# Kernel tuning notes

Hardware: AMD Instinct MI355X
Metric: run time of the kernel (lower is better)

## Reference

```python
"""Hybrid decoder layer stack: parallel gated token mixers (short gated conv + differential attention
with T5 relative bias), memory cross-attention, product-key expert retrieval (PEER) channel mixer.

Inputs:  x (BATCH, SEQ, D_MODEL) float32, mem (BATCH, 256, D_MODEL) float32, plus parameters.
Output:  (BATCH, SEQ, D_MODEL) float32.
"""
import math
import jax, jax.numpy as jnp
from jax import lax
import numpy as np

D_MODEL = 1024
BATCH = 1
SEQ = 16384
DEPTH = 1

CONV_DIM = 1024
CONV_WIDTH = 3
DIFF_HEADS = 8
DIFF_HEAD_DIM = 64
DIFF_V_DIM = 2 * DIFF_HEAD_DIM
Q_BLOCK = 128
N_BUCKETS = 32
MAX_DISTANCE = 128
MEM_LEN = 256
CROSS_HEADS = 4
CROSS_HEAD_DIM = D_MODEL // CROSS_HEADS
PEER_HEADS = 8
N_KEYS = 128
N_EXPERTS = N_KEYS * N_KEYS
PEER_TOPK = 16
PEER_DK = 256
PEER_DK_HALF = PEER_DK // 2
PEER_CHUNK = 128

IN_SPLITS = [CONV_DIM, CONV_DIM, CONV_DIM,
             DIFF_HEADS * 2 * DIFF_HEAD_DIM,
             DIFF_HEADS * 2 * DIFF_HEAD_DIM,
             DIFF_HEADS * DIFF_V_DIM,
             D_MODEL, D_MODEL]
IN_COLS = sum(IN_SPLITS)


def rmsnorm(x, g, eps=1e-6):
    x32 = x.astype(jnp.float32)
    y = x32 * lax.rsqrt(jnp.mean(x32 * x32, axis=-1, keepdims=True) + eps)
    return (y * g.astype(jnp.float32)).astype(x.dtype)


def t5_bucket(dist):
    """Causal (unidirectional) T5 bucket of distance q-k >= 0; 32 buckets, log-spaced past 16."""
    n = jnp.maximum(dist, 0)
    max_exact = N_BUCKETS // 2
    nf = jnp.maximum(n, 1).astype(jnp.float32)
    large = max_exact + (jnp.log(nf / max_exact) / math.log(MAX_DISTANCE / max_exact)
                         * (N_BUCKETS - max_exact)).astype(jnp.int32)
    large = jnp.minimum(large, N_BUCKETS - 1)
    return jnp.where(n < max_exact, n, large)


def short_conv_mixer(b_gate, c_gate, xc, conv_w, w_out):
    """y = W_out(B * causal_depthwise_conv3(C * x)); inputs (B,S,CONV_DIM)."""
    u = c_gate * xc
    rhs = conv_w.reshape(CONV_WIDTH, 1, CONV_DIM).astype(u.dtype)
    conv = lax.conv_general_dilated(u, rhs, window_strides=(1,), padding=[(CONV_WIDTH - 1, 0)],
                                    dimension_numbers=('NWC', 'WIO', 'NWC'),
                                    feature_group_count=CONV_DIM)
    return (b_gate * conv) @ w_out


def diff_attention(q, k, v, rel_bias, lam, lam_init, subln_g):
    """q,k: (B,S,H,2,dh); v: (B,S,H,2dh). Causal differential attention swept over query blocks."""
    b, s = q.shape[0], q.shape[1]
    nb = s // Q_BLOCK
    scale = DIFF_HEAD_DIM ** -0.5
    qb = q.reshape(b, nb, Q_BLOCK, DIFF_HEADS, 2, DIFF_HEAD_DIM).swapaxes(0, 1)
    kpos = jnp.arange(s, dtype=jnp.int32)

    def block(args):
        qi, blk = args
        qpos = blk * Q_BLOCK + jnp.arange(Q_BLOCK, dtype=jnp.int32)
        rel = qpos[:, None] - kpos[None, :]
        bias = jnp.transpose(rel_bias[t5_bucket(rel)], (2, 0, 1)).astype(jnp.float32)
        logits = jnp.einsum('bqhcd,bkhcd->bhcqk', qi, k).astype(jnp.float32) * scale
        logits = logits + bias[None, :, None]
        logits = jnp.where(rel[None, None, None] >= 0, logits, -1e30)
        p = jax.nn.softmax(logits, axis=-1)
        a = p[:, :, 0] - lam * p[:, :, 1]
        return jnp.einsum('bhqk,bkhe->bqhe', a.astype(v.dtype), v)

    out = lax.map(block, (qb, jnp.arange(nb, dtype=jnp.int32)))
    out = out.swapaxes(0, 1).reshape(b, s, DIFF_HEADS, DIFF_V_DIM)
    out = rmsnorm(out, subln_g, eps=1e-5) * (1.0 - lam_init)
    return out.reshape(b, s, DIFF_HEADS * DIFF_V_DIM)


def cross_attention(h, m, w_cq, w_ckv, w_co):
    b, s, _ = h.shape
    q = (h @ w_cq).reshape(b, s, CROSS_HEADS, CROSS_HEAD_DIM)
    kv = (m @ w_ckv).reshape(b, m.shape[1], 2, CROSS_HEADS, CROSS_HEAD_DIM)
    k, v = kv[:, :, 0], kv[:, :, 1]
    logits = jnp.einsum('bshd,bmhd->bhsm', q, k).astype(jnp.float32) * (CROSS_HEAD_DIM ** -0.5)
    p = jax.nn.softmax(logits, axis=-1).astype(v.dtype)
    o = jnp.einsum('bhsm,bmhd->bshd', p, v).reshape(b, s, CROSS_HEADS * CROSS_HEAD_DIM)
    return o @ w_co


def peer_ffn(h, w_pq, sub_keys, peer_u, peer_v):
    """Product-key retrieval of single-neuron experts; h: (B,S,D)."""
    b, s, d = h.shape
    hf = h.reshape(b * s // PEER_CHUNK, PEER_CHUNK, d)

    def chunk(hc):
        q = (hc @ w_pq).reshape(PEER_CHUNK, PEER_HEADS, 2, PEER_DK_HALF)
        sc = jnp.einsum('thcd,chnd->thcn', q, sub_keys).astype(jnp.float32)
        vals, idx = lax.top_k(sc, PEER_TOPK)
        cand = vals[:, :, 0, :, None] + vals[:, :, 1, None, :]
        cand_idx = idx[:, :, 0, :, None] * N_KEYS + idx[:, :, 1, None, :]
        top_s, top_c = lax.top_k(cand.reshape(PEER_CHUNK, PEER_HEADS, PEER_TOPK * PEER_TOPK), PEER_TOPK)
        experts = jnp.take_along_axis(
            cand_idx.reshape(PEER_CHUNK, PEER_HEADS, PEER_TOPK * PEER_TOPK), top_c, axis=-1)
        g = jax.nn.softmax(top_s, axis=-1)
        ue = peer_u[experts]
        ve = peer_v[experts]
        act = jax.nn.gelu(jnp.einsum('td,thkd->thk', hc, ue).astype(jnp.float32), approximate=False)
        return jnp.einsum('thk,thkd->td', (g * act).astype(ve.dtype), ve)

    return lax.map(chunk, hf).reshape(b, s, d)


def setup_inputs(seed: int = 0) -> dict:
    key = jax.random.key(seed)
    ks = jax.random.split(key, 32)
    f32 = jnp.float32
    D = D_MODEL

    def nrm(k, shape, scale):
        return jax.random.normal(k, shape, f32) * scale

    def gain(k, shape):
        return 1.0 + 0.02 * jax.random.normal(k, shape, f32)

    return {
        "x": nrm(ks[0], (BATCH, SEQ, D), 1.0),
        "mem": nrm(ks[1], (BATCH, MEM_LEN, D), 1.0),
        "norm_mix_g": gain(ks[2], (DEPTH, D)),
        "w_in": nrm(ks[3], (DEPTH, D, IN_COLS), D ** -0.5),
        "conv_w": nrm(ks[4], (DEPTH, CONV_WIDTH, CONV_DIM), CONV_WIDTH ** -0.5),
        "w_conv_out": nrm(ks[5], (DEPTH, CONV_DIM, D), CONV_DIM ** -0.5),
        "lambda_q1": nrm(ks[6], (DEPTH, DIFF_HEAD_DIM), 0.1),
        "lambda_k1": nrm(ks[7], (DEPTH, DIFF_HEAD_DIM), 0.1),
        "lambda_q2": nrm(ks[8], (DEPTH, DIFF_HEAD_DIM), 0.1),
        "lambda_k2": nrm(ks[9], (DEPTH, DIFF_HEAD_DIM), 0.1),
        "subln_g": gain(ks[10], (DEPTH, DIFF_V_DIM)),
        "w_attn_out": nrm(ks[11], (DEPTH, DIFF_HEADS * DIFF_V_DIM, D), (DIFF_HEADS * DIFF_V_DIM) ** -0.5),
        "w_mix_out": nrm(ks[12], (DEPTH, D, D), D ** -0.5),
        "rel_bias": nrm(ks[13], (N_BUCKETS, DIFF_HEADS), 0.5),
        "norm_cross_g": gain(ks[14], (DEPTH, D)),
        "norm_mem_g": gain(ks[15], (DEPTH, D)),
        "w_cq": nrm(ks[16], (DEPTH, D, CROSS_HEADS * CROSS_HEAD_DIM), D ** -0.5),
        "w_ckv": nrm(ks[17], (DEPTH, D, 2 * CROSS_HEADS * CROSS_HEAD_DIM), D ** -0.5),
        "w_co": nrm(ks[18], (DEPTH, CROSS_HEADS * CROSS_HEAD_DIM, D), (CROSS_HEADS * CROSS_HEAD_DIM) ** -0.5),
        "norm_ffn_g": gain(ks[19], (DEPTH, D)),
        "w_pq": nrm(ks[20], (DEPTH, D, PEER_HEADS * PEER_DK), D ** -0.5),
        "sub_keys": nrm(ks[21], (DEPTH, 2, PEER_HEADS, N_KEYS, PEER_DK_HALF), PEER_DK_HALF ** -0.5),
        "peer_u": nrm(ks[22], (DEPTH, N_EXPERTS, D), D ** -0.5),
        "peer_v": nrm(ks[23], (DEPTH, N_EXPERTS, D), D ** -0.5),
        "final_g": gain(ks[24], (D,)),
    }


def reference(x, mem, norm_mix_g, w_in, conv_w, w_conv_out, lambda_q1, lambda_k1, lambda_q2, lambda_k2,
              subln_g, w_attn_out, w_mix_out, rel_bias, norm_cross_g, norm_mem_g, w_cq, w_ckv, w_co,
              norm_ffn_g, w_pq, sub_keys, peer_u, peer_v, final_g):
    b, s, _ = x.shape
    split_points = list(np.cumsum(IN_SPLITS)[:-1])
    for l in range(DEPTH):
        h = rmsnorm(x, norm_mix_g[l])
        proj = h @ w_in[l]
        cb, cc, cx, q, k, v, gc, ga = jnp.split(proj, split_points, axis=-1)
        y_conv = short_conv_mixer(cb, cc, cx, conv_w[l], w_conv_out[l])
        lam_init = 0.8 - 0.6 * math.exp(-0.3 * l)
        lam = (jnp.exp(jnp.sum(lambda_q1[l] * lambda_k1[l]).astype(jnp.float32))
               - jnp.exp(jnp.sum(lambda_q2[l] * lambda_k2[l]).astype(jnp.float32)) + lam_init)
        q = q.reshape(b, s, DIFF_HEADS, 2, DIFF_HEAD_DIM)
        k = k.reshape(b, s, DIFF_HEADS, 2, DIFF_HEAD_DIM)
        v = v.reshape(b, s, DIFF_HEADS, DIFF_V_DIM)
        y_attn = diff_attention(q, k, v, rel_bias, lam, lam_init, subln_g[l]) @ w_attn_out[l]
        merged = jax.nn.sigmoid(gc) * y_conv + jax.nn.sigmoid(ga) * y_attn
        x = x + merged @ w_mix_out[l]
        hc = rmsnorm(x, norm_cross_g[l])
        m = rmsnorm(mem, norm_mem_g[l])
        x = x + cross_attention(hc, m, w_cq[l], w_ckv[l], w_co[l])
        hf = rmsnorm(x, norm_ffn_g[l])
        x = x + peer_ffn(hf, w_pq[l], sub_keys[l], peer_u[l], peer_v[l])
    return rmsnorm(x, final_g)
```

## Files before the change

kernel.hip:

```cpp
#include <hip/hip_runtime.h>
#include <math.h>
#include <cstdio>
#include <cstdint>
namespace pg8 {
#define PG8_LAS __attribute__((address_space(3)))
typedef unsigned short bf16_t;
typedef short bf16x8 __attribute__((ext_vector_type(8)));
typedef float f32x4 __attribute__((ext_vector_type(4)));
typedef unsigned u32x4 __attribute__((ext_vector_type(4)));
constexpr int BM = 256, BK = 64, HALF = 128, HTB = HALF * BK * 2  , STAGE_BYTES = 8 * HTB, NXCD = 8, WGM = 8;

__host__ __device__ __forceinline__ int lds_byte(int r, int c) { const int st = (r >> 4) * 2 + (c >> 5), rr = r & 15, cc = c & 31, ob = rr * 64 + cc * 2; return st * 1024 + (ob ^ (((ob >> 9) & 1) << 5)); }
__host__ __device__ __forceinline__ void stage_rc(int b, int& R, int& C) { const int st = b / 1024, sb = b % 1024, swz = sb ^ (((sb >> 9) & 1) << 5); R = (st >> 1) * 16 + swz / 64; C = (st & 1) * 32 + (swz % 64) / 2; }
__host__ __device__ __forceinline__ int perm32(int rho) { const int n = rho >> 4, i = rho & 15; return 8 * (i >> 2) + 4 * n + (i & 3); }

struct Unit { int pm, pn; };
struct Gemm { const bf16_t* A; const bf16_t* Bt; int M, N, K, lda, ldb; };
struct Split { int ksplit; long long dA2, dB2; };

struct StaticOrder {
    int nM, nN, nwg, G, c;
    __host__ __device__ void init(int M, int N, int G_, int c_) { nM = M / BM; nN = N / BM; nwg = nM * nN; G = G_; c = c_; }
    __host__ __device__ bool next(int i, Unit& u) const {
        const long L = (long)i * G + c; if (L >= nwg) return false;
        int wgid = (int)L; { const int q = nwg / NXCD, r = nwg % NXCD, xcd = wgid % NXCD, off = wgid / NXCD; wgid = (xcd < r ? xcd * (q + 1) : r * (q + 1) + (xcd - r) * q) + off; }
        const int nig = WGM * nN, gid = wgid / nig, fm = gid * WGM, gsz = (nM - fm) < WGM ? (nM - fm) : WGM;
        u.pm = fm + ((wgid % nig) % gsz); u.pn = (wgid % nig) / gsz; return true;
    }
    __device__ __forceinline__ void a_ready(const Unit&) const {}
    __device__ __forceinline__ void done(const Unit&) const {}
};

typedef float f32x2 __attribute__((ext_vector_type(2)));
typedef __bf16 bf16x2v __attribute__((ext_vector_type(2)));
__device__ __forceinline__ unsigned cvt_pk_bf16(float lo, float hi) { const f32x2 v = {lo, hi}; const bf16x2v b = __builtin_convertvector(v, bf16x2v); return __builtin_bit_cast(unsigned, b); }
template <class E, class = void> struct HasPrefetch { static constexpr bool value = false; };
template <class E> struct HasPrefetch<E, decltype((void)&E::prefetch)> { static constexpr bool value = true; };
template <class Epi, class Sched, bool ALIGN_EPI = false, bool SP2 = false, bool SPLIT = false>
__device__ __forceinline__ void gemm_phase(int wv, PG8_LAS unsigned char* lds, const Gemm g, const Sched& S, const Epi& E, const Split sp = Split{0, 0, 0}) {
    int tid_; asm volatile("v_mbcnt_lo_u32_b32 %0, -1, 0\n\tv_mbcnt_hi_u32_b32 %0, -1, %0" : "=v"(tid_)); tid_ += wv * 64;
    const int tid = tid_, wid = __builtin_amdgcn_readfirstlane(tid >> 6), lane = tid & 63, wr = wid >> 2, wc = wid & 3, fr = lane & 15, fq = lane >> 4;
    const int K = g.K, nt = K / BK;
    unsigned voffA[2], voffB[2];
#pragma unroll
    for (int i = 0; i < 2; ++i) { int R, C; stage_rc(tid * 16 + i * 8192, R, C); const int Rb = Epi::PERM ? ((R & ~31) + perm32(R & 31)) : R;
        voffA[i] = (unsigned)(R * g.lda + C) * 2u; voffB[i] = (unsigned)(Rb * g.ldb + C) * 2u; }
    const size_t kstep = (size_t)(BK * 2);
    const size_t hstepA = (size_t)HALF * g.lda * 2, hstepB = (size_t)HALF * g.ldb * 2;
    const size_t tstepA = 2 * hstepA, tstepB = 2 * hstepB;
    const unsigned ldsw = (unsigned)wid * 1024u;
    const int aoff = lds_byte(wr * 64 + fr, fq * 8), boff = lds_byte(wc * 32 + fr, fq * 8);
#define PG8_SA(b, h) (((b) * 2 + (h)) * HTB)
#define PG8_SB(b, h) ((4 + (b) * 2 + (h)) * HTB)
#define PG8_STAGE(bufoff, gbase, voff) do { _Pragma("unroll") for (int _i = 0; _i < 2; ++_i) \
        __builtin_amdgcn_global_load_lds((const unsigned*)((const char*)(gbase) + (voff)[_i]), (PG8_LAS unsigned*)(lds + (bufoff) + ldsw + _i * 8192), 16, 0, 0); } while (0)
#define PG8_LDA(dst, b, h) do { _Pragma("unroll") for (int m = 0; m < 4; ++m) _Pragma("unroll") for (int k = 0; k < 2; ++k) dst[m][k] = *(const PG8_LAS bf16x8*)(lds + PG8_SA(b, h) + aoff + m * 2048 + k * 1024); } while (0)
#define PG8_LDB(dst, b, h) do { _Pragma("unroll") for (int n = 0; n < 2; ++n) _Pragma("unroll") for (int k = 0; k < 2; ++k) dst[n][k] = *(const PG8_LAS bf16x8*)(lds + PG8_SB(b, h) + boff + n * 2048 + k * 1024); } while (0)
#define PG8_MMA(ai, bj, At, Bt) do { __builtin_amdgcn_s_setprio(1); _Pragma("unroll") for (int m = 0; m < 4; ++m) _Pragma("unroll") for (int n = 0; n < 2; ++n) _Pragma("unroll") for (int k = 0; k < 2; ++k) \
        acc[ai][bj][m][n] = __builtin_amdgcn_mfma_f32_16x16x32_bf16(Bt[n][k], At[m][k], acc[ai][bj][m][n], 0, 0, 0); __builtin_amdgcn_s_setprio(0); } while (0)
#define PG8_WAIT_V(n) asm volatile("s_waitcnt vmcnt(" #n ")" ::: "memory")
#define PG8_WAIT_L(n) asm volatile("s_waitcnt lgkmcnt(" #n ")" ::: "memory")
#define PG8_BAR __builtin_amdgcn_s_barrier()
#define PG8_SCHED __builtin_amdgcn_sched_barrier(0)
    Unit cur, nxt; int ui = 0;
    if (!S.next(0, cur)) return;
    f32x4 acc[2][2][4][2];
#pragma unroll
    for (int a = 0; a < 2; ++a)
#pragma unroll
        for (int b = 0; b < 2; ++b)
#pragma unroll
            for (int m = 0; m < 4; ++m)
#pragma unroll
                for (int n = 0; n < 2; ++n) acc[a][b][m][n] = (f32x4){0.f, 0.f, 0.f, 0.f};
    bf16x8 At[4][2], B0[2][2], B1[2][2];
    const char* cA = (const char*)g.A + (size_t)cur.pm * tstepA; const char* cB = (const char*)g.Bt + (size_t)cur.pn * tstepB;
    S.a_ready(cur);
    if constexpr (HasPrefetch<Epi>::value) E.prefetch(cur, lds, wid);
    if constexpr (SP2) {
        PG8_STAGE(PG8_SB(0, 0), cB, voffB); PG8_STAGE(PG8_SB(0, 1), cB + hstepB, voffB); PG8_STAGE(PG8_SA(0, 0), cA, voffA); PG8_STAGE(PG8_SA(0, 1), cA + hstepA, voffA);
        if (wr == 1) PG8_BAR;
        PG8_WAIT_V(2); PG8_BAR;
        PG8_STAGE(PG8_SB(1, 0), cB + kstep, voffB); PG8_STAGE(PG8_SA(1, 0), cA + kstep, voffA); PG8_STAGE(PG8_SB(1, 1), cB + hstepB + kstep, voffB);
        PG8_WAIT_V(6); PG8_BAR;
    } else {
        PG8_STAGE(PG8_SB(0, 0), cB, voffB); PG8_STAGE(PG8_SA(0, 0), cA, voffA); PG8_STAGE(PG8_SB(0, 1), cB + hstepB, voffB); PG8_STAGE(PG8_SA(0, 1), cA + hstepA, voffA);
        if (wr == 1) PG8_BAR;
        PG8_WAIT_V(4); PG8_BAR;
        PG8_STAGE(PG8_SB(1, 0), cB + kstep, voffB); PG8_STAGE(PG8_SA(1, 0), cA + kstep, voffA); PG8_STAGE(PG8_SB(1, 1), cB + hstepB + kstep, voffB);
        PG8_WAIT_V(6); PG8_BAR;
    }
    for (;;) {
        const bool has_next = S.next(ui + 1, nxt);
        const char* nA = has_next ? (const char*)g.A + (size_t)nxt.pm * tstepA : cA; const char* nB = has_next ? (const char*)g.Bt + (size_t)nxt.pn * tstepB : cB;
        for (int t = 0; t < nt; t += 2) {
            const bool last = (t == nt - 2);
            long long oa1 = 0, oa2 = 0, ob2 = 0;
            if constexpr (SPLIT) { if (t == sp.ksplit) E.mid(acc, cur, wr, wc, fr, fq);
                if (t >= sp.ksplit) oa1 = sp.dA2; if (t + 2 >= sp.ksplit) { oa2 = sp.dA2; ob2 = sp.dB2; } }
            const char* a1 = cA + (size_t)(t + 1) * kstep + oa1;
            const char* a2 = last ? nA : cA + (size_t)(t + 2) * kstep + oa2; const char* b2 = last ? nB : cB + (size_t)(t + 2) * kstep + ob2;
            const char* a3 = a2 + kstep; const char* b3 = b2 + kstep;
            if (last && has_next) S.a_ready(nxt);
            if constexpr (SP2) {
            PG8_LDB(B0, 0, 0); PG8_LDB(B1, 0, 1); PG8_SCHED; PG8_LDA(At, 0, 0); PG8_STAGE(PG8_SA(1, 1), a1 + hstepA, voffA);
            PG8_WAIT_V(8); PG8_WAIT_L(0); PG8_BAR; PG8_MMA(0, 0, At, B0); PG8_MMA(0, 1, At, B1); PG8_BAR; PG8_SCHED;
            PG8_LDA(At, 0, 1); PG8_STAGE(PG8_SB(0, 0), b2, voffB); PG8_STAGE(PG8_SB(0, 1), b2 + hstepB, voffB); PG8_STAGE(PG8_SA(0, 0), a2, voffA);
            PG8_WAIT_V(8); PG8_WAIT_L(0); PG8_BAR; PG8_MMA(1, 0, At, B0); PG8_MMA(1, 1, At, B1); PG8_BAR; PG8_SCHED;
            PG8_LDB(B0, 1, 0); PG8_LDB(B1, 1, 1); PG8_SCHED; PG8_LDA(At, 1, 0); PG8_STAGE(PG8_SA(0, 1), a2 + hstepA, voffA);
            PG8_WAIT_V(8); PG8_WAIT_L(0); PG8_BAR; PG8_MMA(0, 0, At, B0); PG8_MMA(0, 1, At, B1); PG8_BAR; PG8_SCHED;
            PG8_LDA(At, 1, 1); PG8_STAGE(PG8_SB(1, 0), b3, voffB); PG8_STAGE(PG8_SB(1, 1), b3 + hstepB, voffB); PG8_STAGE(PG8_SA(1, 0), a3, voffA);
            PG8_WAIT_V(8); PG8_WAIT_L(0); PG8_BAR; PG8_MMA(1, 0, At, B0); PG8_MMA(1, 1, At, B1); PG8_BAR; PG8_SCHED;
            } else {
            PG8_LDB(B0, 0, 0); PG8_SCHED; PG8_LDA(At, 0, 0); PG8_STAGE(PG8_SA(1, 1), a1 + hstepA, voffA);
            PG8_WAIT_L(8); PG8_BAR; PG8_WAIT_L(0); PG8_MMA(0, 0, At, B0); PG8_BAR; PG8_SCHED;
            PG8_LDB(B1, 0, 1); PG8_STAGE(PG8_SB(0, 0), b2, voffB);
            PG8_BAR; PG8_WAIT_L(0); PG8_MMA(0, 1, At, B1); PG8_BAR;
            PG8_LDA(At, 0, 1); PG8_STAGE(PG8_SA(0, 0), a2, voffA);
            PG8_BAR; PG8_WAIT_L(0); PG8_MMA(1, 0, At, B0); PG8_BAR; PG8_SCHED;
            PG8_STAGE(PG8_SB(0, 1), b2 + hstepB, voffB);
            PG8_WAIT_V(6); PG8_BAR; PG8_MMA(1, 1, At, B1); PG8_BAR;
            PG8_LDB(B0, 1, 0); PG8_SCHED; PG8_LDA(At, 1, 0); PG8_STAGE(PG8_SA(0, 1), a2 + hstepA, voffA);
            PG8_WAIT_L(8); PG8_BAR; PG8_WAIT_L(0); PG8_MMA(0, 0, At, B0); PG8_BAR; PG8_SCHED;
            PG8_LDB(B1, 1, 1); PG8_STAGE(PG8_SB(1, 0), b3, voffB);
            PG8_BAR; PG8_WAIT_L(0); PG8_MMA(0, 1, At, B1); PG8_BAR;
            PG8_LDA(At, 1, 1); PG8_STAGE(PG8_SA(1, 0), a3, voffA);
            PG8_BAR; PG8_WAIT_L(0); PG8_MMA(1, 0, At, B0); PG8_BAR; PG8_SCHED;
            PG8_STAGE(PG8_SB(1, 1), b3 + hstepB, voffB);
            PG8_WAIT_V(6); PG8_BAR; PG8_MMA(1, 1, At, B1); PG8_BAR;
            }
        }
        if constexpr (ALIGN_EPI) { if (wr == 0) PG8_BAR; }
        if constexpr (!Epi::AFTER_DRAIN) { E(acc, cur, wr, wc, fr, fq); S.done(cur); }
        if (!has_next) break;
#pragma unroll
        for (int a = 0; a < 2; ++a)
#pragma unroll
            for (int b = 0; b < 2; ++b)
#pragma unroll
                for (int m = 0; m < 4; ++m)
#pragma unroll
                    for (int n = 0; n < 2; ++n) acc[a][b][m][n] = (f32x4){0.f, 0.f, 0.f, 0.f};
        cur = nxt; cA = nA; cB = nB; ++ui;
        if constexpr (HasPrefetch<Epi>::value) E.prefetch(cur, lds, wid);
        if constexpr (ALIGN_EPI) { if (wr == 1) PG8_BAR; }
    }
    PG8_WAIT_V(0);
    if constexpr (!ALIGN_EPI) { if (wr == 0) PG8_BAR; }
    PG8_BAR;
    if constexpr (Epi::AFTER_DRAIN) { E.fused(acc, cur, wr, wc, fr, fq, lds, wid, lane); S.done(cur); }
#undef PG8_SA
#undef PG8_SB
#undef PG8_STAGE
#undef PG8_LDA
#undef PG8_LDB
#undef PG8_MMA
#undef PG8_WAIT_V
#undef PG8_WAIT_L
#undef PG8_BAR
#undef PG8_SCHED
}
}


constexpr int S = 16384, D = 1024, NCOLS = 8192, MEMN = 256;
typedef unsigned short bf16;
typedef float f32x4 __attribute__((ext_vector_type(4)));
typedef unsigned u32x4 __attribute__((ext_vector_type(4)));
typedef unsigned u32x2 __attribute__((ext_vector_type(2)));
__device__ __forceinline__ void st16wt(void* p, u32x4 v) { asm volatile("global_store_dwordx4 %0, %1, off sc1\n\ts_nop 1" :: "v"(p), "v"(v) : "memory"); }
#define LAS __attribute__((address_space(3)))

__device__ const unsigned char T5_BUCKET[128] = {0, 1, 2, 3, 4, 5, 6, 7, 8, 9, 10, 11, 12, 13, 14, 15, 16, 16, 16, 17, 17, 18, 18, 18, 19, 19, 19, 20, 20, 20, 20, 21, 21, 21, 21, 22, 22, 22, 22, 22, 23, 23, 23, 23, 23, 23, 24, 24, 24, 24, 24, 24, 25, 25, 25, 25, 25, 25, 25, 26, 26, 26, 26, 26, 26, 26, 26, 27, 27, 27, 27, 27, 27, 27, 27, 27, 27, 28, 28, 28, 28, 28, 28, 28, 28, 28, 28, 29, 29, 29, 29, 29, 29, 29, 29, 29, 29, 29, 29, 30, 30, 30, 30, 30, 30, 30, 30, 30, 30, 30, 30, 30, 30, 31, 31, 31, 31, 31, 31, 31, 31, 31, 31, 31, 31, 31, 31, 31};

constexpr size_t MiB = 1u << 20;
constexpr size_t WS_CTL = 0, WS_KMAX = 32768  , WS_RSTD0 = 512 * 1024;
constexpr size_t WS_WT_IN = 1 * MiB, WS_WT_CONV = 17 * MiB, WS_WT_ATTN = 19 * MiB, WS_WT_MIX = 21 * MiB, WS_WT_CQ = 23 * MiB, WS_WT_CO = 25 * MiB, WS_WT_PQ = 27 * MiB;
constexpr size_t WS_SUBK = 31 * MiB, WS_KV = 32 * MiB, WS_SS1 = 34 * MiB, WS_SS2 = 35 * MiB;
constexpr size_t WS_TOPK = 36 * MiB  , WS_PU = 196 * MiB  , WS_PV = 228 * MiB  ;
constexpr size_t WS_WQK = 23 * MiB  , WS_VW = 212 * MiB  ;
constexpr size_t WS_BTAB = 640 * 1024  ;
constexpr size_t WS_PQS = 52 * MiB  , WS_KS = 132 * MiB  ;
constexpr size_t WS_A0 = 36 * MiB, WS_A1 = 68 * MiB, WS_A2 = 100 * MiB, WS_A3 = 132 * MiB, WS_A4 = 164 * MiB, WS_A5 = 196 * MiB, WS_A6 = 228 * MiB, WS_END = 260 * MiB;

__device__ __forceinline__ float wave_sum(float v) {
#pragma unroll
    for (int o = 1; o < 64; o <<= 1) v += __shfl_xor(v, o);
    return v;
}
__device__ __forceinline__ float wave_max(float v) {
#pragma unroll
    for (int o = 1; o < 64; o <<= 1) v = fmaxf(v, __shfl_xor(v, o));
    return v;
}
__device__ __forceinline__ int opaque_tid(int wv) { int t; asm volatile("v_mbcnt_lo_u32_b32 %0, -1, 0\n\tv_mbcnt_hi_u32_b32 %0, -1, %0" : "=v"(t)); return t + wv * 64; }
__device__ __forceinline__ unsigned f2bf(float f) { unsigned u = __builtin_bit_cast(unsigned, f); return (u + 0x7fffu + ((u >> 16) & 1u)) >> 16; }
__device__ __forceinline__ unsigned pk2(float lo, float hi) { return pg8::cvt_pk_bf16(lo, hi); }
__device__ __forceinline__ float bflo(unsigned w) { return __builtin_bit_cast(float, w << 16); }
__device__ __forceinline__ float bfhi(unsigned w) { return __builtin_bit_cast(float, w & 0xffff0000u); }
__device__ __forceinline__ float sigmoidf_(float x) { return __builtin_amdgcn_rcpf(1.0f + __builtin_amdgcn_exp2f(x * -1.4426950408889634f)); }

struct Args { const float* in[25]; float* out; unsigned char* ws; int ph_lo, ph_hi; };
enum { I_X = 0, I_MEM, I_NORM_MIX_G, I_W_IN, I_CONV_W, I_W_CONV_OUT, I_LQ1, I_LK1, I_LQ2, I_LK2, I_SUBLN_G, I_W_ATTN_OUT, I_W_MIX_OUT, I_REL_BIAS, I_NORM_CROSS_G, I_NORM_MEM_G,
       I_W_CQ, I_W_CKV, I_W_CO, I_NORM_FFN_G, I_W_PQ, I_SUB_KEYS, I_PEER_U, I_PEER_V, I_FINAL_G };

namespace pg8 {
template <int CTRL> __device__ __forceinline__ float dppf(float x) { return __builtin_bit_cast(float, __builtin_amdgcn_mov_dpp(__builtin_bit_cast(int, x), CTRL, 0xf, 0xf, true)); }
__device__ __forceinline__ float row16_max(float v) { v = fmaxf(v, dppf<0xB1>(v)); v = fmaxf(v, dppf<0x4E>(v)); v = fmaxf(v, dppf<0x141>(v)); return fmaxf(v, dppf<0x140>(v)); }
__device__ __forceinline__ float xrow16_max(float x) {
    auto s = __builtin_amdgcn_permlane16_swap(__float_as_uint(x), __float_as_uint(x), false, false); x = fmaxf(__uint_as_float(s[0]), __uint_as_float(s[1]));
    auto t = __builtin_amdgcn_permlane32_swap(__float_as_uint(x), __float_as_uint(x), false, false); return fmaxf(__uint_as_float(t[0]), __uint_as_float(t[1])); }
__device__ __forceinline__ float xrow16_sum(float x) {
    auto s = __builtin_amdgcn_permlane16_swap(__float_as_uint(x), __float_as_uint(x), false, false); x = __uint_as_float(s[0]) + __uint_as_float(s[1]);
    auto t = __builtin_amdgcn_permlane32_swap(__float_as_uint(x), __float_as_uint(x), false, false); return __uint_as_float(t[0]) + __uint_as_float(t[1]); }
__device__ __forceinline__ u32x4 pack8(const f32x4& v0, const f32x4& v1) { u32x4 w; w.x = cvt_pk_bf16(v0[0], v0[1]); w.y = cvt_pk_bf16(v0[2], v0[3]); w.z = cvt_pk_bf16(v1[0], v1[1]); w.w = cvt_pk_bf16(v1[2], v1[3]); return w; }
struct EpiProj {
    static constexpr bool PERM = true, AFTER_DRAIN = false;
    const float* rstd_g; bf16_t *CB, *U, *Q, *K, *V, *SGC, *SGA; float qscale; unsigned* KMAX; PG8_LAS float* rl;
    __device__ __forceinline__ void prefetch(const Unit& u, PG8_LAS unsigned char* lds, int wid) const {
        if (wid == 0) { int ln; asm volatile("v_mbcnt_lo_u32_b32 %0, -1, 0\n\tv_mbcnt_hi_u32_b32 %0, -1, %0" : "=v"(ln));
            __builtin_amdgcn_global_load_lds((const unsigned*)(rstd_g + u.pm * BM + ln * 4), (PG8_LAS unsigned*)rl, 16, 0, 0); }
    }
    __device__ __forceinline__ void operator()(const f32x4 (&acc)[2][2][4][2], const Unit& u, int wr, int wc, int fr0, int fq) const {
        int fr = fr0; asm volatile("" : "+v"(fr));
        const int row0 = u.pm * BM + wr * 64 + fr, pn = u.pn, colw = wc * 32 + 8 * fq;
        const PG8_LAS float* rstd = rl - u.pm * BM;
        if (pn >= 4 && pn < 12) {
            const int col = 128 * (pn - 4) + colw;
#pragma unroll
            for (int ai = 0; ai < 2; ++ai)
#pragma unroll
                for (int m = 0; m < 4; ++m) { const int row = row0 + ai * HALF + m * 16; const float rs = rstd[row], r2 = rs * rs;
                    const f32x4 v0 = acc[ai][0][m][0] * acc[ai][1][m][0] * r2, v1 = acc[ai][0][m][1] * acc[ai][1][m][1] * r2;
                    *(u32x4*)(U + (size_t)row * 1024 + col) = pack8(v0, v1); }
            return;
        }
        bf16_t* base; int cbase; float sc = 1.f; bool gate = false;
        if (pn < 4) { base = CB; cbase = pn * 256; }
        else if (pn < 16) { base = Q; cbase = (pn - 12) * 256; sc = qscale; }
        else if (pn < 20) { base = K; cbase = (pn - 16) * 256; }
        else if (pn < 24) { base = V; cbase = (pn - 20) * 256; }
        else if (pn < 28) { base = SGC; cbase = (pn - 24) * 256; gate = true; }
        else { base = SGA; cbase = (pn - 28) * 256; gate = true; }
#pragma unroll
        for (int ai = 0; ai < 2; ++ai)
#pragma unroll
            for (int m = 0; m < 4; ++m) { const int row = row0 + ai * HALF + m * 16; const float rs = rstd[row] * sc;
#pragma unroll
                for (int bj = 0; bj < 2; ++bj) { f32x4 v0 = acc[ai][bj][m][0] * rs, v1 = acc[ai][bj][m][1] * rs;
                    if (gate) {
#pragma unroll
                        for (int e = 0; e < 4; ++e) { v0[e] = sigmoidf_(v0[e]); v1[e] = sigmoidf_(v1[e]); } }
                    *(u32x4*)(base + (size_t)row * 1024 + cbase + bj * HALF + colw) = pack8(v0, v1); } }
        if (pn >= 16 && pn < 20) {
            float mx[2] = {0.f, 0.f};
#pragma unroll
            for (int ai = 0; ai < 2; ++ai)
#pragma unroll
                for (int m = 0; m < 4; ++m) { const float rs = rstd[row0 + ai * HALF + m * 16];
#pragma unroll
                    for (int bj = 0; bj < 2; ++bj) { const f32x4 v0 = acc[ai][bj][m][0] * rs, v1 = acc[ai][bj][m][1] * rs;
                        const float s = xrow16_sum(((v0[0] * v0[0] + v0[1] * v0[1]) + (v0[2] * v0[2] + v0[3] * v0[3])) + ((v1[0] * v1[0] + v1[1] * v1[1]) + (v1[2] * v1[2] + v1[3] * v1[3])));
                        mx[bj] = fmaxf(mx[bj], s); } }
#pragma unroll
            for (int bj = 0; bj < 2; ++bj) { float v = mx[bj];
                v = row16_max(v);
                if (fr == 0 && fq == 0) atomicMax(KMAX + (((pn - 16) * 2 + bj) * 2 + (wc >> 1)) * 2 + (wc & 1), __float_as_uint(v)); }
        }
    }
};
struct EpiGateT {
    static constexpr bool PERM = true, AFTER_DRAIN = false;
    const bf16_t* SG; float* T;
    __device__ __forceinline__ void operator()(const f32x4 (&acc)[2][2][4][2], const Unit& u, int wr, int wc, int fr0, int fq) const {
        int fr = fr0; asm volatile("" : "+v"(fr));
        const int row0 = u.pm * BM + wr * 64 + fr, col0 = u.pn * BM + wc * 32 + 8 * fq;
#pragma unroll
        for (int ai = 0; ai < 2; ++ai)
#pragma unroll
            for (int m = 0; m < 4; ++m) { const size_t off = (size_t)(row0 + ai * HALF + m * 16) * 1024 + col0;
#pragma unroll
                for (int bj = 0; bj < 2; ++bj) { const u32x4 g = *(const u32x4*)(SG + off + bj * HALF);
                    f32x4 g0 = {bflo(g.x), bfhi(g.x), bflo(g.y), bfhi(g.y)}, g1 = {bflo(g.z), bfhi(g.z), bflo(g.w), bfhi(g.w)};
                    *(f32x4*)(T + off + bj * HALF) = g0 * acc[ai][bj][m][0]; *(f32x4*)(T + off + bj * HALF + 4) = g1 * acc[ai][bj][m][1]; } }
    }
};
struct EpiMerge {
    static constexpr bool PERM = true, AFTER_DRAIN = false;
    const float* T; const bf16_t* SG; bf16_t* O;
    __device__ __forceinline__ void operator()(const f32x4 (&acc)[2][2][4][2], const Unit& u, int wr, int wc, int fr0, int fq) const {
        int fr = fr0; asm volatile("" : "+v"(fr));
        const int row0 = u.pm * BM + wr * 64 + fr, col0 = u.pn * BM + wc * 32 + 8 * fq;
#pragma unroll
        for (int ai = 0; ai < 2; ++ai)
#pragma unroll
            for (int m = 0; m < 4; ++m) { const size_t off = (size_t)(row0 + ai * HALF + m * 16) * 1024 + col0;
#pragma unroll
                for (int bj = 0; bj < 2; ++bj) { const u32x4 g = *(const u32x4*)(SG + off + bj * HALF);
                    f32x4 g0 = {bflo(g.x), bfhi(g.x), bflo(g.y), bfhi(g.y)}, g1 = {bflo(g.z), bfhi(g.z), bflo(g.w), bfhi(g.w)};
                    const f32x4 t0 = *(const f32x4*)(T + off + bj * HALF), t1 = *(const f32x4*)(T + off + bj * HALF + 4);
                    *(u32x4*)(O + off + bj * HALF) = pack8(t0 + g0 * acc[ai][bj][m][0], t1 + g1 * acc[ai][bj][m][1]); } }
    }
};
struct EpiMergeK {
    static constexpr bool PERM = true, AFTER_DRAIN = false;
    const bf16_t* SGc; const bf16_t* SGa; bf16_t* O;
    __device__ __forceinline__ void mid(f32x4 (&acc)[2][2][4][2], const Unit& u, int wr, int wc, int fr0, int fq) const {
        int fr = fr0; asm volatile("" : "+v"(fr));
        const int row0 = u.pm * BM + wr * 64 + fr, col0 = u.pn * BM + wc * 32 + 8 * fq;
#pragma unroll
        for (int ai = 0; ai < 2; ++ai)
#pragma unroll
            for (int m = 0; m < 4; ++m) { const size_t off = (size_t)(row0 + ai * HALF + m * 16) * 1024 + col0;
#pragma unroll
                for (int bj = 0; bj < 2; ++bj) { const u32x4 c = *(const u32x4*)(SGc + off + bj * HALF), g = *(const u32x4*)(SGa + off + bj * HALF);
                    const f32x4 c0 = {bflo(c.x), bfhi(c.x), bflo(c.y), bfhi(c.y)}, c1 = {bflo(c.z), bfhi(c.z), bflo(c.w), bfhi(c.w)};
                    f32x4 g0 = {bflo(g.x), bfhi(g.x), bflo(g.y), bfhi(g.y)}, g1 = {bflo(g.z), bfhi(g.z), bflo(g.w), bfhi(g.w)};
#pragma unroll
                    for (int e = 0; e < 4; ++e) { g0[e] = c0[e] * __builtin_amdgcn_rcpf(fmaxf(g0[e], 1e-20f)); g1[e] = c1[e] * __builtin_amdgcn_rcpf(fmaxf(g1[e], 1e-20f)); }
                    acc[ai][bj][m][0] *= g0; acc[ai][bj][m][1] *= g1; } }
    }
    __device__ __forceinline__ void operator()(const f32x4 (&acc)[2][2][4][2], const Unit& u, int wr, int wc, int fr0, int fq) const {
        int fr = fr0; asm volatile("" : "+v"(fr));
        const int row0 = u.pm * BM + wr * 64 + fr, col0 = u.pn * BM + wc * 32 + 8 * fq;
#pragma unroll
        for (int ai = 0; ai < 2; ++ai)
#pragma unroll
            for (int m = 0; m < 4; ++m) { const size_t off = (size_t)(row0 + ai * HALF + m * 16) * 1024 + col0;
#pragma unroll
                for (int bj = 0; bj < 2; ++bj) { const u32x4 g = *(const u32x4*)(SGa + off + bj * HALF);
                    f32x4 g0 = {bflo(g.x), bfhi(g.x), bflo(g.y), bfhi(g.y)}, g1 = {bflo(g.z), bfhi(g.z), bflo(g.w), bfhi(g.w)};
#pragma unroll
                    for (int e = 0; e < 4; ++e) { g0[e] = fmaxf(g0[e], 1e-20f); g1[e] = fmaxf(g1[e], 1e-20f); }
                    st16wt(O + off + bj * HALF, pack8(g0 * acc[ai][bj][m][0], g1 * acc[ai][bj][m][1])); } }
    }
};
struct EpiResid {
    static constexpr bool PERM = true, AFTER_DRAIN = false;
    const float* R; bf16_t* XB; float* SS;
    __device__ __forceinline__ void operator()(const f32x4 (&acc)[2][2][4][2], const Unit& u, int wr, int wc, int fr0, int fq) const {
        int fr = fr0; asm volatile("" : "+v"(fr));
        const int row0 = u.pm * BM + wr * 64 + fr, col0 = u.pn * BM + wc * 32 + 8 * fq;
#pragma unroll
        for (int ai = 0; ai < 2; ++ai)
#pragma unroll
            for (int m = 0; m < 4; ++m) { const int row = row0 + ai * HALF + m * 16; const size_t off = (size_t)row * 1024 + col0; float ss = 0.f;
#pragma unroll
                for (int bj = 0; bj < 2; ++bj) {
                    const f32x4 x0 = *(const f32x4*)(R + off + bj * HALF) + acc[ai][bj][m][0], x1 = *(const f32x4*)(R + off + bj * HALF + 4) + acc[ai][bj][m][1];
                    st16wt(XB + off + bj * HALF, pack8(x0, x1));
                    ss += (x0[0] * x0[0] + x0[1] * x0[1]) + (x0[2] * x0[2] + x0[3] * x0[3]) + (x1[0] * x1[0] + x1[1] * x1[1]) + (x1[2] * x1[2] + x1[3] * x1[3]); }
                ss = xrow16_sum(ss);
                if (fq == 0) SS[(size_t)row * 16 + u.pn * 4 + wc] = ss; }
    }
};
struct EpiResidB {
    static constexpr bool PERM = true, AFTER_DRAIN = false;
    bf16_t* XB; float* SS;
    __device__ __forceinline__ void operator()(const f32x4 (&acc)[2][2][4][2], const Unit& u, int wr, int wc, int fr0, int fq) const {
        int fr = fr0; asm volatile("" : "+v"(fr));
        const int row0 = u.pm * BM + wr * 64 + fr, col0 = u.pn * BM + wc * 32 + 8 * fq;
#pragma unroll
        for (int ai = 0; ai < 2; ++ai)
#pragma unroll
            for (int m = 0; m < 4; ++m) { const int row = row0 + ai * HALF + m * 16; const size_t off = (size_t)row * 1024 + col0; float ss = 0.f;
#pragma unroll
                for (int bj = 0; bj < 2; ++bj) { const u32x4 g = *(const u32x4*)(XB + off + bj * HALF);
                    const f32x4 r0 = {bflo(g.x), bfhi(g.x), bflo(g.y), bfhi(g.y)}, r1 = {bflo(g.z), bfhi(g.z), bflo(g.w), bfhi(g.w)};
                    const f32x4 x0 = r0 + acc[ai][bj][m][0], x1 = r1 + acc[ai][bj][m][1];
                    st16wt(XB + off + bj * HALF, pack8(x0, x1));
                    ss += (x0[0] * x0[0] + x0[1] * x0[1]) + (x0[2] * x0[2] + x0[3] * x0[3]) + (x1[0] * x1[0] + x1[1] * x1[1]) + (x1[2] * x1[2] + x1[3] * x1[3]); }
                ss = xrow16_sum(ss);
                if (fq == 0) SS[(size_t)row * 16 + u.pn * 4 + wc] = ss; }
    }
};
struct EpiRowScale {
    static constexpr bool PERM = true, AFTER_DRAIN = false;
    const float* SS; bf16_t* O; int ldc; float sc;
    __device__ __forceinline__ void operator()(const f32x4 (&acc)[2][2][4][2], const Unit& u, int wr, int wc, int fr0, int fq) const {
        int fr = fr0; asm volatile("" : "+v"(fr));
        const int row0 = u.pm * BM + wr * 64 + fr, col0 = u.pn * BM + wc * 32 + 8 * fq;
#pragma unroll
        for (int ai = 0; ai < 2; ++ai)
#pragma unroll
            for (int m = 0; m < 4; ++m) { const int row = row0 + ai * HALF + m * 16;
                const f32x4* sp = (const f32x4*)(SS + (size_t)row * 16); const f32x4 s4 = (sp[0] + sp[1]) + (sp[2] + sp[3]);
                const float rs = sc / sqrtf(((s4[0] + s4[1]) + (s4[2] + s4[3])) * (1.0f / 1024.0f) + 1e-6f);
#pragma unroll
                for (int bj = 0; bj < 2; ++bj) *(u32x4*)(O + (size_t)row * ldc + col0 + bj * HALF) = pack8(acc[ai][bj][m][0] * rs, acc[ai][bj][m][1] * rs); }
    }
};

__device__ __forceinline__ unsigned f2ord(float f) { const unsigned u = __builtin_bit_cast(unsigned, f); return u ^ ((unsigned)((int)u >> 31) | 0x80000000u); }
__device__ __forceinline__ float ord2f(unsigned k) { const unsigned u = (k & 0x80000000u) ? (k ^ 0x80000000u) : ~k; return __builtin_bit_cast(float, u); }
#define PG8_CSWAP(a, b) do { const unsigned hi_ = (a) > (b) ? (a) : (b), lo_ = (a) > (b) ? (b) : (a); (a) = hi_; (b) = lo_; } while (0)
__device__ __forceinline__ void sort16_desc(unsigned (&k)[16]) {
#pragma unroll
    for (int sz = 2; sz <= 16; sz <<= 1)
#pragma unroll
        for (int st = sz >> 1; st > 0; st >>= 1)
#pragma unroll
            for (int i = 0; i < 16; ++i) { const int l = i ^ st; if (l > i) { if ((i & sz) == 0) PG8_CSWAP(k[i], k[l]); else PG8_CSWAP(k[l], k[i]); } }
}
__device__ __forceinline__ void merge16_desc(unsigned (&a)[16], const unsigned (&b)[16]) {
#pragma unroll
    for (int i = 0; i < 16; ++i) a[i] = a[i] > b[15 - i] ? a[i] : b[15 - i];
#pragma unroll
    for (int st = 8; st > 0; st >>= 1)
#pragma unroll
        for (int i = 0; i < 16; ++i) { const int l = i ^ st; if (l > i) PG8_CSWAP(a[i], a[l]); }
}
struct EpiKeys {
    static constexpr bool PERM = true, AFTER_DRAIN = false;
    const float* SS; unsigned* KS;
    __device__ __forceinline__ void operator()(const f32x4 (&acc)[2][2][4][2], const Unit& u, int wr, int wc, int fr0, int fq) const {
        int fr = fr0; asm volatile("" : "+v"(fr));
#pragma unroll
        for (int ai = 0; ai < 2; ++ai)
#pragma unroll
            for (int m = 0; m < 4; ++m) { const int row = ai * HALF + wr * 64 + m * 16 + fr;
                const f32x4* sp = (const f32x4*)(SS + (size_t)(u.pm * BM + row) * 16); const f32x4 s4 = (sp[0] + sp[1]) + (sp[2] + sp[3]);
                const float rs = 1.0f / sqrtf(((s4[0] + s4[1]) + (s4[2] + s4[3])) * (1.0f / 1024.0f) + 1e-6f);
#pragma unroll
                for (int bj = 0; bj < 2; ++bj)
#pragma unroll
                    for (int n = 0; n < 2; ++n) { const int cw = wc * 32 + 8 * fq + 4 * n; u32x4 k;
#pragma unroll
                        for (int e = 0; e < 4; ++e) k[e] = (f2ord(acc[ai][bj][m][n][e] * rs) & ~0x7Fu) | (unsigned)(127 - (cw + e));
                        *(u32x4*)(KS + row * 256 + bj * HALF + cw) = k; } }
    }
};
__device__ __forceinline__ void topk_from_keys(int tid, const unsigned* KS, unsigned* TOPK, int tok0, int h) {
#pragma unroll 1
    for (int ai = 0; ai < 2; ++ai) {
        const int j = tid & 1, rl = (tid >> 1) & 127, c = tid >> 8;
        const unsigned* src = KS + (ai * 128 + rl) * 256 + c * 128 + j * 64;
        unsigned best[16], cur[16];
        { const u32x4 a0 = *(const u32x4*)src, a1 = *(const u32x4*)(src + 4), a2 = *(const u32x4*)(src + 8), a3 = *(const u32x4*)(src + 12);
#pragma unroll
          for (int e = 0; e < 4; ++e) { best[e] = a0[e]; best[4 + e] = a1[e]; best[8 + e] = a2[e]; best[12 + e] = a3[e]; } }
        sort16_desc(best);
#pragma unroll 1
        for (int gq = 1; gq < 4; ++gq) {
            const u32x4 a0 = *(const u32x4*)(src + gq * 16), a1 = *(const u32x4*)(src + gq * 16 + 4), a2 = *(const u32x4*)(src + gq * 16 + 8), a3 = *(const u32x4*)(src + gq * 16 + 12);
#pragma unroll
            for (int e = 0; e < 4; ++e) { cur[e] = a0[e]; cur[4 + e] = a1[e]; cur[8 + e] = a2[e]; cur[12 + e] = a3[e]; }
            sort16_desc(cur); merge16_desc(best, cur); }
#pragma unroll
        for (int i = 0; i < 16; ++i) cur[i] = (unsigned)__shfl_xor((int)best[i], 1);
        merge16_desc(best, cur);
        unsigned* dst = TOPK + ((size_t)(tok0 + ai * 128 + rl) * 8 + h) * 32 + c * 16 + j * 8;
        u32x4 w0, w1;
        if (j == 0) { w0 = (u32x4){best[0], best[1], best[2], best[3]}; w1 = (u32x4){best[4], best[5], best[6], best[7]}; }
        else { w0 = (u32x4){best[8], best[9], best[10], best[11]}; w1 = (u32x4){best[12], best[13], best[14], best[15]}; }
        st16wt(dst, w0); st16wt(dst + 4, w1);
    }
}
struct EpiKeysTopk {
    static constexpr bool PERM = true, AFTER_DRAIN = true;
    const float* SS; unsigned* TOPK;
    __device__ __forceinline__ void fused(f32x4 (&acc)[2][2][4][2], const Unit& u, int wr, int wc, int fr0, int fq, PG8_LAS unsigned char* lds, int wid, int lane) const {
        int fr = fr0; asm volatile("" : "+v"(fr));
        const int tid = wid * 64 + lane;
#pragma unroll
        for (int ai = 0; ai < 2; ++ai) {
#pragma unroll
            for (int m = 0; m < 4; ++m) { const int lr = wr * 64 + m * 16 + fr;
                const f32x4* sp = (const f32x4*)(SS + (size_t)(u.pm * BM + ai * HALF + lr) * 16); const f32x4 s4 = (sp[0] + sp[1]) + (sp[2] + sp[3]);
                const float rs = 1.0f / sqrtf(((s4[0] + s4[1]) + (s4[2] + s4[3])) * (1.0f / 1024.0f) + 1e-6f);
#pragma unroll
                for (int bj = 0; bj < 2; ++bj)
#pragma unroll
                    for (int n = 0; n < 2; ++n) { const int cw = wc * 32 + 8 * fq + 4 * n, col = bj * HALF + cw; u32x4 k;
#pragma unroll
                        for (int e = 0; e < 4; ++e) k[e] = (f2ord(acc[ai][bj][m][n][e] * rs) & ~0x7Fu) | (unsigned)(127 - (cw + e));
                        *(PG8_LAS u32x4*)(lds + lr * 1024 + (((col >> 2) ^ ((2 * lr + ((col >> 6) & 1)) & 15)) << 4)) = k; } }
            asm volatile("s_waitcnt lgkmcnt(0)\n\ts_barrier" ::: "memory");
            { const int j = tid & 1, rl = (tid >> 1) & 127, c = tid >> 8, sw = (2 * rl + j) & 15;
              const PG8_LAS unsigned char* src = lds + rl * 1024 + (2 * c + j) * 256;
              unsigned best[16], cur[16];
              u32x4 kk[16];
#pragma unroll
              for (int q = 0; q < 16; ++q) kk[q] = *(const PG8_LAS u32x4*)(src + ((q ^ sw) << 4));
#pragma unroll
              for (int e = 0; e < 4; ++e) { best[e] = kk[0][e]; best[4 + e] = kk[1][e]; best[8 + e] = kk[2][e]; best[12 + e] = kk[3][e]; }
              sort16_desc(best);
#pragma unroll
              for (int gq = 1; gq < 4; ++gq) {
#pragma unroll
                  for (int e = 0; e < 4; ++e) { cur[e] = kk[4 * gq][e]; cur[4 + e] = kk[4 * gq + 1][e]; cur[8 + e] = kk[4 * gq + 2][e]; cur[12 + e] = kk[4 * gq + 3][e]; }
                  sort16_desc(cur); merge16_desc(best, cur); }
#pragma unroll
              for (int i = 0; i < 16; ++i) cur[i] = (unsigned)__shfl_xor((int)best[i], 1);
              merge16_desc(best, cur);
              unsigned* dst = TOPK + ((size_t)(u.pm * BM + ai * HALF + rl) * 8 + u.pn) * 32 + c * 16 + j * 8;
              u32x4 w0, w1;
              if (j == 0) { w0 = (u32x4){best[0], best[1], best[2], best[3]}; w1 = (u32x4){best[4], best[5], best[6], best[7]}; }
              else { w0 = (u32x4){best[8], best[9], best[10], best[11]}; w1 = (u32x4){best[12], best[13], best[14], best[15]}; }
              st16wt(dst, w0); st16wt(dst + 4, w1); }
            asm volatile("s_waitcnt lgkmcnt(0)\n\ts_barrier" ::: "memory");
        }
    }
};
struct EpiSoftmaxP {
    static constexpr bool PERM = true, AFTER_DRAIN = true;
    bf16_t* P; PG8_LAS float* lrow;
    __device__ __forceinline__ void fused(f32x4 (&acc)[2][2][4][2], const Unit& u, int wr, int wc, int fr0, int fq, PG8_LAS unsigned char* lds, int wid, int lane) const {
        int fr = fr0; asm volatile("" : "+v"(fr));
        PG8_LAS float* MX = (PG8_LAS float*)lds; PG8_LAS float* SM = MX + 1024;
#pragma unroll
        for (int ai = 0; ai < 2; ++ai)
#pragma unroll
            for (int m = 0; m < 4; ++m) { float mx = -INFINITY;
#pragma unroll
                for (int bj = 0; bj < 2; ++bj)
#pragma unroll
                    for (int n = 0; n < 2; ++n)
#pragma unroll
                        for (int e = 0; e < 4; ++e) mx = fmaxf(mx, acc[ai][bj][m][n][e]);
                mx = xrow16_max(mx);
                if (fq == 0) MX[(ai * HALF + wr * 64 + m * 16 + fr) * 4 + wc] = mx; }
        asm volatile("s_waitcnt lgkmcnt(0)\n\ts_barrier" ::: "memory");
#pragma unroll
        for (int ai = 0; ai < 2; ++ai)
#pragma unroll
            for (int m = 0; m < 4; ++m) { const int row = ai * HALF + wr * 64 + m * 16 + fr;
                const f32x4 m4 = *(const PG8_LAS f32x4*)(MX + row * 4); const float rm = fmaxf(fmaxf(m4[0], m4[1]), fmaxf(m4[2], m4[3])); float s = 0.f;
#pragma unroll
                for (int bj = 0; bj < 2; ++bj) { f32x4 p0, p1;
#pragma unroll
                    for (int e = 0; e < 4; ++e) { p0[e] = __builtin_amdgcn_exp2f(acc[ai][bj][m][0][e] - rm); p1[e] = __builtin_amdgcn_exp2f(acc[ai][bj][m][1][e] - rm); }
                    s += ((p0[0] + p0[1]) + (p0[2] + p0[3])) + ((p1[0] + p1[1]) + (p1[2] + p1[3]));
                    *(u32x4*)(P + (size_t)row * 256 + bj * HALF + wc * 32 + 8 * fq) = pack8(p0, p1); }
                s = xrow16_sum(s);
                if (fq == 0) SM[row * 4 + wc] = s; }
        asm volatile("s_waitcnt lgkmcnt(0)\n\ts_barrier" ::: "memory");
        const int tid = wid * 64 + lane;
        if (tid < 256) { const f32x4 s4 = *(const PG8_LAS f32x4*)(SM + tid * 4); lrow[tid] = (s4[0] + s4[1]) + (s4[2] + s4[3]); }
    }
};
struct EpiSoftmaxFull {
    static constexpr bool PERM = true, AFTER_DRAIN = true;
    const float* SS; bf16_t* P; float sc;
    __device__ __forceinline__ void fused(f32x4 (&acc)[2][2][4][2], const Unit& u, int wr, int wc, int fr0, int fq, PG8_LAS unsigned char* lds, int wid, int lane) const {
        int fr = fr0; asm volatile("" : "+v"(fr));
        PG8_LAS float* MX = (PG8_LAS float*)lds; PG8_LAS float* SM = MX + 1024;
#pragma unroll
        for (int ai = 0; ai < 2; ++ai)
#pragma unroll
            for (int m = 0; m < 4; ++m) { const int lr = ai * HALF + wr * 64 + m * 16 + fr, row = u.pm * BM + lr; float mx = -INFINITY;
                const f32x4* sp = (const f32x4*)(SS + (size_t)row * 16); const f32x4 s4 = (sp[0] + sp[1]) + (sp[2] + sp[3]);
                const float rs = sc / sqrtf(((s4[0] + s4[1]) + (s4[2] + s4[3])) * (1.0f / 1024.0f) + 1e-6f);
#pragma unroll
                for (int bj = 0; bj < 2; ++bj)
#pragma unroll
                    for (int n = 0; n < 2; ++n) { acc[ai][bj][m][n] *= rs;
#pragma unroll
                        for (int e = 0; e < 4; ++e) mx = fmaxf(mx, acc[ai][bj][m][n][e]); }
                mx = xrow16_max(mx);
                if (fq == 0) MX[lr * 4 + wc] = mx; }
        asm volatile("s_waitcnt lgkmcnt(0)\n\ts_barrier" ::: "memory");
#pragma unroll
        for (int ai = 0; ai < 2; ++ai)
#pragma unroll
            for (int m = 0; m < 4; ++m) { const int lr = ai * HALF + wr * 64 + m * 16 + fr;
                const f32x4 m4 = *(const PG8_LAS f32x4*)(MX + lr * 4); const float rm = fmaxf(fmaxf(m4[0], m4[1]), fmaxf(m4[2], m4[3])); float s = 0.f;
#pragma unroll
                for (int bj = 0; bj < 2; ++bj)
#pragma unroll
                    for (int n = 0; n < 2; ++n) {
#pragma unroll
                        for (int e = 0; e < 4; ++e) acc[ai][bj][m][n][e] = __builtin_amdgcn_exp2f(acc[ai][bj][m][n][e] - rm);
                        s += (acc[ai][bj][m][n][0] + acc[ai][bj][m][n][1]) + (acc[ai][bj][m][n][2] + acc[ai][bj][m][n][3]); }
                s = xrow16_sum(s);
                if (fq == 0) SM[lr * 4 + wc] = s; }
        asm volatile("s_waitcnt lgkmcnt(0)\n\ts_barrier" ::: "memory");
#pragma unroll
        for (int ai = 0; ai < 2; ++ai)
#pragma unroll
            for (int m = 0; m < 4; ++m) { const int lr = ai * HALF + wr * 64 + m * 16 + fr;
                const f32x4 s4 = *(const PG8_LAS f32x4*)(SM + lr * 4); const float inv = 1.0f / ((s4[0] + s4[1]) + (s4[2] + s4[3]));
#pragma unroll
                for (int bj = 0; bj < 2; ++bj)
                    st16wt(P + (size_t)(u.pm * BM + lr) * 1024 + u.pn * BM + bj * HALF + wc * 32 + 8 * fq, pack8(acc[ai][bj][m][0] * inv, acc[ai][bj][m][1] * inv)); }
    }
};
struct EpiCO {
    static constexpr bool PERM = true, AFTER_DRAIN = false;
    bf16_t* O; const PG8_LAS float* lrow;
    __device__ __forceinline__ void operator()(const f32x4 (&acc)[2][2][4][2], const Unit& u, int wr, int wc, int fr0, int fq) const {
        int fr = fr0; asm volatile("" : "+v"(fr));
#pragma unroll
        for (int ai = 0; ai < 2; ++ai)
#pragma unroll
            for (int m = 0; m < 4; ++m) { const int row = ai * HALF + wr * 64 + m * 16 + fr; const float inv = 1.0f / lrow[row];
#pragma unroll
                for (int bj = 0; bj < 2; ++bj) *(u32x4*)(O + (size_t)row * 1024 + bj * HALF + wc * 32 + 8 * fq) = pack8(acc[ai][bj][m][0] * inv, acc[ai][bj][m][1] * inv); }
    }
};
struct OneUnit {
    int pm, pn;
    __device__ __forceinline__ bool next(int i, Unit& u) const { if (i) return false; u.pm = pm; u.pn = pn; return true; }
    __device__ __forceinline__ void a_ready(const Unit&) const {}
    __device__ __forceinline__ void done(const Unit&) const {}
};
}

__device__ __forceinline__ int win_src_col(int n) {
    if (n < 1024 || n >= 3072) return n;
    const int t = (n - 1024) >> 8, j = (n - 1024) & 255;
    return j < 128 ? 1024 + 128 * t + j : 2048 + 128 * t + (j - 128);
}
__device__ __forceinline__ void p0_prologue(int wv, const Args& a, LAS unsigned char* lds, int blk, int G) {
    const int tid = opaque_tid(wv), lane = tid & 63, wave = tid >> 6;
    unsigned char* ws = a.ws;
    LAS float* tl = (LAS float*)lds;
    {
        f32x4 cur[8], nxt[8]; const float* gcur = nullptr; const float* gnxt = nullptr;
#define P0_DECODE(job, W, ldw, nb, kb, Wt, gain, perm) do { \
            if ((job) < 512) { W = a.in[I_W_IN]; ldw = NCOLS; kb = (job) >> 5; nb = (job) & 31; Wt = (bf16*)(ws + WS_WT_IN); gain = a.in[I_NORM_MIX_G]; perm = true; } \
            else { const int mat = ((job) - 512) >> 6, idx = ((job) - 512) & 63; kb = idx >> 2; nb = idx & 3; ldw = 1024; gain = nullptr; perm = false; \
                if (mat == 0) { W = a.in[I_W_CONV_OUT]; Wt = (bf16*)(ws + WS_WT_CONV); } \
                else if (mat == 1) { W = a.in[I_W_ATTN_OUT]; Wt = (bf16*)(ws + WS_WT_ATTN); } \
                else if (mat == 2) { W = a.in[I_W_MIX_OUT]; Wt = (bf16*)(ws + WS_WT_MIX); } \
                else { W = a.in[I_W_CO]; Wt = (bf16*)(ws + WS_WT_CO); } } } while (0)
#define P0_LOAD(dst, gv, job) do { const float* W; int ldw, nb, kb; bf16* Wt; const float* gain; bool perm; P0_DECODE(job, W, ldw, nb, kb, Wt, gain, perm); (void)Wt; \
            const int k0 = kb * 64, c = tid & 63, nd0 = nb * 256 + 64 * (c >> 4), ns0 = (perm ? win_src_col(nd0) : nd0) + 4 * (c & 15); gv = gain ? gain + k0 : nullptr; \
            _Pragma("unroll") for (int i = 0; i < 8; ++i) dst[i] = *(const f32x4*)(W + (size_t)(k0 + (tid >> 6) + 8 * i) * ldw + ns0); } while (0)
        if (blk < 768) P0_LOAD(cur, gcur, blk);
        for (int job = blk; job < 768; job += G) {
            if (job + G < 768) P0_LOAD(nxt, gnxt, job + G);
#pragma unroll
            for (int i = 0; i < 8; ++i) { const int kk = (tid >> 6) + 8 * i, c = tid & 63; const float gk = gcur ? gcur[kk] : 1.0f; LAS float* d = tl + kk * 257 + 4 * c;
                d[0] = cur[i][0] * gk; d[1] = cur[i][1] * gk; d[2] = cur[i][2] * gk; d[3] = cur[i][3] * gk; }
            __syncthreads();
            { const float* W; int ldw, nb, kb; bf16* Wt; const float* gain; bool perm; P0_DECODE(job, W, ldw, nb, kb, Wt, gain, perm); (void)W; (void)ldw; (void)gain; (void)perm;
#pragma unroll
              for (int r = 0; r < 4; ++r) { const int idx = tid + 512 * r, nn = idx >> 3, kq = idx & 7; const LAS float* s = tl + (kq * 8) * 257 + nn;
                  u32x4 o; o.x = pk2(s[0], s[257]); o.y = pk2(s[2 * 257], s[3 * 257]); o.z = pk2(s[4 * 257], s[5 * 257]); o.w = pk2(s[6 * 257], s[7 * 257]);
                  st16wt(Wt + (size_t)(nb * 256 + nn) * 1024 + kb * 64 + kq * 8, o); } }
            __syncthreads();
#pragma unroll
            for (int i = 0; i < 8; ++i) cur[i] = nxt[i];
            gcur = gnxt;
        }
#undef P0_DECODE
#undef P0_LOAD
    }
    { const float* x = a.in[I_X]; bf16* XB = (bf16*)(ws + WS_A0); float* rstd0 = (float*)(ws + WS_RSTD0);
      f32x4 v[4], w4[4]; int row = blk * 8 + wave;
#define P0_XLOAD(dst, r) do { const f32x4* xr = (const f32x4*)(x + (size_t)(r) * D) + 2 * lane; dst[0] = xr[0]; dst[1] = xr[1]; dst[2] = xr[128]; dst[3] = xr[129]; } while (0)
      if (row < S) P0_XLOAD(v, row);
      for (; row < S; row += G * 8) {
          if (row + G * 8 < S) P0_XLOAD(w4, row + G * 8);
          float s = 0.f;
#pragma unroll
          for (int j = 0; j < 4; ++j) s += (v[j][0] * v[j][0] + v[j][1] * v[j][1]) + (v[j][2] * v[j][2] + v[j][3] * v[j][3]);
          s = wave_sum(s);
          if (lane == 0) rstd0[row] = 1.0f / sqrtf(s * (1.0f / D) + 1e-6f);
          bf16* o = XB + (size_t)row * D + 8 * lane;
#pragma unroll
          for (int j = 0; j < 2; ++j) { u32x4 w; w.x = pk2(v[2 * j][0], v[2 * j][1]); w.y = pk2(v[2 * j][2], v[2 * j][3]); w.z = pk2(v[2 * j + 1][0], v[2 * j + 1][1]); w.w = pk2(v[2 * j + 1][2], v[2 * j + 1][3]);
              st16wt(o + 512 * j, w); }
#pragma unroll
          for (int j = 0; j < 4; ++j) v[j] = w4[j];
      }
#undef P0_XLOAD
    }
    { typedef short bf16x8_t __attribute__((ext_vector_type(8))); typedef float f32x16_t __attribute__((ext_vector_type(16)));
      LAS bf16* mnb = (LAS bf16*)lds;
      LAS float* red = (LAS float*)(lds + 32 * 1032 * 2);
      const float* mem = a.in[I_MEM]; const float* g = a.in[I_NORM_MEM_G]; const float* Wc = a.in[I_W_CKV]; bf16* KC = (bf16*)(ws + WS_KV); bf16* VC = KC + 4 * 256 * 256;
      const int r32 = lane & 31, kg = lane >> 5;
      for (int wb = blk; wb < 256; wb += G) {
          const int m0 = (wb >> 5) * 32, n0 = (wb & 31) * 64;
          __syncthreads();
#pragma unroll
          for (int r = 0; r < 4; ++r) { const int rr = wave * 4 + r; const f32x4* mr = (const f32x4*)(mem + (size_t)(m0 + rr) * D) + lane; f32x4 v[4]; float s = 0.f;
#pragma unroll
              for (int j = 0; j < 4; ++j) { v[j] = mr[64 * j]; s += (v[j][0] * v[j][0] + v[j][1] * v[j][1]) + (v[j][2] * v[j][2] + v[j][3] * v[j][3]); }
              s = wave_sum(s); const float rs = 1.0f / sqrtf(s * (1.0f / D) + 1e-6f);
#pragma unroll
              for (int j = 0; j < 4; ++j) { const f32x4 gg = ((const f32x4*)g)[lane + 64 * j]; const f32x4 y = v[j] * rs * gg; u32x2 w; w.x = pk2(y[0], y[1]); w.y = pk2(y[2], y[3]);
                  *(LAS u32x2*)(mnb + rr * 1032 + 4 * (lane + 64 * j)) = w; } }
          __syncthreads();
          const int it = wave & 1, kq = wave >> 1, ncol = n0 + 32 * it + r32;
          f32x16_t acc;
#pragma unroll
          for (int r = 0; r < 16; ++r) acc[r] = 0.f;
#pragma unroll 1
          for (int half = 0; half < 2; ++half) {
              float wv_[8][8];
#pragma unroll
              for (int s = 0; s < 8; ++s)
#pragma unroll
                  for (int j = 0; j < 8; ++j) wv_[s][j] = Wc[(size_t)(256 * kq + 128 * half + 16 * s + 8 * kg + j) * 2048 + ncol];
#pragma unroll
              for (int s = 0; s < 8; ++s) {
                  u32x4 bw; bw.x = pk2(wv_[s][0], wv_[s][1]); bw.y = pk2(wv_[s][2], wv_[s][3]); bw.z = pk2(wv_[s][4], wv_[s][5]); bw.w = pk2(wv_[s][6], wv_[s][7]);
                  const bf16x8_t af = *(const LAS bf16x8_t*)(mnb + r32 * 1032 + 256 * kq + 128 * half + 16 * s + 8 * kg);
                  acc = __builtin_amdgcn_mfma_f32_32x32x16_bf16(af, __builtin_bit_cast(bf16x8_t, bw), acc, 0, 0, 0); }
          }
#pragma unroll
          for (int r = 0; r < 16; ++r) red[((it * 4 + kq) * 16 + r) * 64 + lane] = acc[r];
          __syncthreads();
          if (kq == 0) {
#pragma unroll
              for (int r = 0; r < 16; ++r) acc[r] = (red[((it * 4 + 0) * 16 + r) * 64 + lane] + red[((it * 4 + 1) * 16 + r) * 64 + lane]) + (red[((it * 4 + 2) * 16 + r) * 64 + lane] + red[((it * 4 + 3) * 16 + r) * 64 + lane]);
              if (ncol < 1024) {
#pragma unroll
                  for (int r = 0; r < 16; ++r) KC[((size_t)(ncol >> 8) * 256 + (m0 + (r & 3) + 8 * (r >> 2) + 4 * kg)) * 256 + (ncol & 255)] = (bf16)f2bf(acc[r]);
              } else {
#pragma unroll
                  for (int r = 0; r < 16; ++r) VC[((size_t)((ncol - 1024) >> 8) * 256 + (m0 + (r & 3) + 8 * (r >> 2) + 4 * kg)) * 256 + (ncol & 255)] = (bf16)f2bf(acc[r]);
              }
          }
      }
      __syncthreads(); }
    { typedef short bf16x8_t __attribute__((ext_vector_type(8))); typedef float f32x16_t __attribute__((ext_vector_type(16)));
      const float* sk = a.in[I_SUB_KEYS]; const float* wpq = a.in[I_W_PQ]; const float* gf = a.in[I_NORM_FFN_G]; bf16* WT = (bf16*)(ws + WS_WT_PQ);
      const int r32 = lane & 31, kg = lane >> 5;
      for (int item = blk * 8 + wave; item < 2048; item += G * 8) {
          const int hc = item >> 7, h = hc >> 1, c = hc & 1, kt = (item >> 2) & 31, nt = item & 3;
          const float* ap = wpq + (size_t)(kt * 32 + r32) * 2048 + hc * 128 + 8 * kg;
          const float* bp = sk + ((size_t)((c * 8 + h) * 128 + nt * 32 + r32)) * 128 + 8 * kg;
          const float gk = gf[kt * 32 + r32];
          f32x4 av[8][2], bv[8][2];
#pragma unroll
          for (int s = 0; s < 8; ++s) { av[s][0] = *(const f32x4*)(ap + 16 * s); av[s][1] = *(const f32x4*)(ap + 16 * s + 4); bv[s][0] = *(const f32x4*)(bp + 16 * s); bv[s][1] = *(const f32x4*)(bp + 16 * s + 4); }
          f32x16_t acc;
#pragma unroll
          for (int r = 0; r < 16; ++r) acc[r] = 0.f;
#pragma unroll
          for (int s = 0; s < 8; ++s) {
              const f32x4 a0 = av[s][0] * gk, a1 = av[s][1] * gk;
              u32x4 aw, bw; aw.x = pk2(a0[0], a0[1]); aw.y = pk2(a0[2], a0[3]); aw.z = pk2(a1[0], a1[1]); aw.w = pk2(a1[2], a1[3]);
              bw.x = pk2(bv[s][0][0], bv[s][0][1]); bw.y = pk2(bv[s][0][2], bv[s][0][3]); bw.z = pk2(bv[s][1][0], bv[s][1][1]); bw.w = pk2(bv[s][1][2], bv[s][1][3]);
              acc = __builtin_amdgcn_mfma_f32_32x32x16_bf16(__builtin_bit_cast(bf16x8_t, aw), __builtin_bit_cast(bf16x8_t, bw), acc, 0, 0, 0); }
          bf16* dst = WT + (size_t)(hc * 128 + nt * 32 + r32) * 1024 + kt * 32 + 4 * kg;
#pragma unroll
          for (int q = 0; q < 4; ++q) { u32x2 w; w.x = pk2(acc[4 * q], acc[4 * q + 1]); w.y = pk2(acc[4 * q + 2], acc[4 * q + 3]); *(u32x2*)(dst + 8 * q) = w; }
      } }
    if (blk == 0) { float* BT = (float*)(ws + WS_BTAB); const float* rb = a.in[I_REL_BIAS];
        for (int i = tid; i < 8 * 132; i += 512) { const int h = i / 132, j = i - h * 132; float v = 0.f;
            if (j < 129) { const int b = j < 128 ? (int)T5_BUCKET[j] : 31; v = (rb[b * 8 + h] - rb[31 * 8 + h]) * 1.4426950408889634f; }
            else if (j == 129) { float m = -INFINITY; for (int b = 0; b < 32; ++b) m = fmaxf(m, rb[b * 8 + h] * 1.4426950408889634f); v = m; }
            else if (j == 130) v = rb[31 * 8 + h] * 1.4426950408889634f;
            BT[i] = v; }
        if (tid == 0) { float s1 = 0.f, s2 = 0.f;
            for (int i = 0; i < 64; ++i) { s1 += a.in[I_LQ1][i] * a.in[I_LK1][i]; s2 += a.in[I_LQ2][i] * a.in[I_LK2][i]; }
            BT[8 * 132] = expf(s1) - expf(s2) + 0.2f; } }
}

__device__ __forceinline__ void cross_fold(int wv, const Args& a, int blk, int G) {
    typedef short bf16x8_t __attribute__((ext_vector_type(8))); typedef float f32x16_t __attribute__((ext_vector_type(16)));
    const int tid = opaque_tid(wv), lane = tid & 63, wave = tid >> 6, r32 = lane & 31, kg = lane >> 5;
    const bf16* KC = (const bf16*)(a.ws + WS_KV); const bf16* VC = KC + 4 * 256 * 256;
    for (int item = blk * 8 + wave; item < 2048; item += G * 8) {
        f32x16_t acc;
#pragma unroll
        for (int r = 0; r < 16; ++r) acc[r] = 0.f;
        bf16* dst;
        if (item < 1024) {
            const int h = item >> 8, kt = (item >> 3) & 31, mt = item & 7;
            const float* ap = a.in[I_W_CQ] + (size_t)(kt * 32 + r32) * 1024 + h * 256 + 8 * kg;
            const bf16* bp = KC + ((size_t)h * 256 + mt * 32 + r32) * 256 + 8 * kg;
            const float gk = a.in[I_NORM_CROSS_G][kt * 32 + r32];
#pragma unroll 1
            for (int half = 0; half < 2; ++half) {
                f32x4 av[8][2]; u32x4 bv[8];
#pragma unroll
                for (int s = 0; s < 8; ++s) { av[s][0] = *(const f32x4*)(ap + 128 * half + 16 * s); av[s][1] = *(const f32x4*)(ap + 128 * half + 16 * s + 4); bv[s] = *(const u32x4*)(bp + 128 * half + 16 * s); }
#pragma unroll
                for (int s = 0; s < 8; ++s) { const f32x4 a0 = av[s][0] * gk, a1 = av[s][1] * gk;
                    u32x4 aw; aw.x = pk2(a0[0], a0[1]); aw.y = pk2(a0[2], a0[3]); aw.z = pk2(a1[0], a1[1]); aw.w = pk2(a1[2], a1[3]);
                    acc = __builtin_amdgcn_mfma_f32_32x32x16_bf16(__builtin_bit_cast(bf16x8_t, aw), __builtin_bit_cast(bf16x8_t, bv[s]), acc, 0, 0, 0); }
            }
            dst = (bf16*)(a.ws + WS_WQK) + (size_t)(h * 256 + mt * 32 + r32) * 1024 + kt * 32 + 4 * kg;
        } else {
            const int it = item - 1024, h = it >> 8, mt = (it >> 5) & 7, nt = it & 31;
            const bf16* ap = VC + ((size_t)h * 256 + mt * 32 + r32) * 256 + 8 * kg;
            const bf16* bp = (const bf16*)(a.ws + WS_WT_CO) + (size_t)(nt * 32 + r32) * 1024 + h * 256 + 8 * kg;
            u32x4 av[16], bv[16];
#pragma unroll
            for (int s = 0; s < 16; ++s) { av[s] = *(const u32x4*)(ap + 16 * s); bv[s] = *(const u32x4*)(bp + 16 * s); }
#pragma unroll
            for (int s = 0; s < 16; ++s) acc = __builtin_amdgcn_mfma_f32_32x32x16_bf16(__builtin_bit_cast(bf16x8_t, av[s]), __builtin_bit_cast(bf16x8_t, bv[s]), acc, 0, 0, 0);
            dst = (bf16*)(a.ws + WS_VW) + (size_t)(nt * 32 + r32) * 1024 + h * 256 + mt * 32 + 4 * kg;
        }
#pragma unroll
        for (int q = 0; q < 4; ++q) { u32x2 w; w.x = pk2(acc[4 * q], acc[4 * q + 1]); w.y = pk2(acc[4 * q + 2], acc[4 * q + 3]); *(u32x2*)(dst + 8 * q) = w; }
    }
}

__device__ __forceinline__ void conv_phase(int wv, const Args& a, int blk, int G) {
    bf16* CB = (bf16*)(a.ws + WS_A1); const bf16* U = (const bf16*)(a.ws + WS_A2); const float* cw = a.in[I_CONV_W];
    const int tid = opaque_tid(wv);
    const int c = (tid & 127) * 8;
    float w0[8], w1[8], w2[8];
#pragma unroll
    for (int e = 0; e < 8; ++e) { w0[e] = cw[c + e]; w1[e] = cw[D + c + e]; w2[e] = cw[2 * D + c + e]; }
    const size_t step = (size_t)G * 512, total = (size_t)S * D / 8;
    for (size_t i0 = (size_t)blk * 512 + tid; i0 < total; i0 += 4 * step) {
        u32x4 cb[4], u2[4], u1[4], u0[4];
#pragma unroll
        for (int q = 0; q < 4; ++q) { const size_t i = i0 + q * step; const int r = (int)(i >> 7);
            cb[q] = u2[q] = u1[q] = u0[q] = (u32x4){0, 0, 0, 0};
            if (i < total) { cb[q] = *(const u32x4*)(CB + i * 8); u2[q] = *(const u32x4*)(U + i * 8);
                if (r >= 1) u1[q] = *(const u32x4*)(U + i * 8 - D);
                if (r >= 2) u0[q] = *(const u32x4*)(U + i * 8 - 2 * D); } }
#pragma unroll
        for (int q = 0; q < 4; ++q) { const size_t i = i0 + q * step;
            u32x4 o;
#pragma unroll
            for (int e = 0; e < 4; ++e) {
                const float lo = bflo(cb[q][e]) * (w0[2 * e] * bflo(u0[q][e]) + w1[2 * e] * bflo(u1[q][e]) + w2[2 * e] * bflo(u2[q][e]));
                const float hi = bfhi(cb[q][e]) * (w0[2 * e + 1] * bfhi(u0[q][e]) + w1[2 * e + 1] * bfhi(u1[q][e]) + w2[2 * e + 1] * bfhi(u2[q][e]));
                o[e] = pk2(lo, hi);
            }
            if (i < total) st16wt(CB + i * 8, o); }
    }
}


namespace att {
typedef short bf16x8 __attribute__((ext_vector_type(8)));
typedef short s16x4 __attribute__((ext_vector_type(4)));
typedef float f32x16 __attribute__((ext_vector_type(16)));
typedef short v4i16_t __attribute__((ext_vector_type(4)));
typedef LAS const char* lds_cptr;
constexpr int SLOT = 16384, LDS_K = 0, LDS_V = 4 * SLOT, LDS_WSF = 8 * SLOT, LDS_BT = LDS_WSF + 2048, LDS_TOTAL = LDS_BT + 1024;
constexpr int LDS_XCH = 0, LDS_OST = 65536;
constexpr float LOG2E = 1.4426950408889634f, THR = 8.0f;
__device__ __forceinline__ int crow(int r, int hi) { return (r & 3) + 8 * (r >> 2) + 4 * hi; }
typedef float f32x2_t __attribute__((ext_vector_type(2))); typedef __bf16 bf16x2_t __attribute__((ext_vector_type(2)));
__device__ __forceinline__ unsigned cvtpk(float lo, float hi) { const f32x2_t v = {lo, hi}; const bf16x2_t b = __builtin_convertvector(v, bf16x2_t); return __builtin_bit_cast(unsigned, b); }
__device__ __forceinline__ void glds16(const void* g, unsigned lds_base) {
    unsigned sv; asm volatile("s_mov_b32 %0, m0\n\ts_mov_b32 m0, %2\n\ts_nop 0\n\tglobal_load_lds_dwordx4 %1, off\n\ts_mov_b32 m0, %0" : "=&s"(sv) : "v"(g), "s"(lds_base) : "memory"); }
template <int IMM> __device__ __forceinline__ void glds16s(unsigned voff, const void* sbase, unsigned lds_base) {
    unsigned sv; asm volatile("s_mov_b32 %0, m0\n\ts_mov_b32 m0, %3\n\ts_nop 0\n\tglobal_load_lds_dwordx4 %1, %2 offset:%c4\n\ts_mov_b32 m0, %0" : "=&s"(sv) : "v"(voff), "s"(sbase), "s"(lds_base), "i"(IMM) : "memory"); }
__device__ __forceinline__ s16x4 vtr(lds_cptr p) { return __builtin_bit_cast(s16x4, __builtin_amdgcn_ds_read_tr16_b64_v4i16((LAS v4i16_t*)p)); }
#define ATT_MX3(a, b, c) __builtin_fmaxf(__builtin_fmaxf((a), (b)), (c))
__device__ __forceinline__ float rowmax(const f32x16& p0, const f32x16& p1) {
    float a = ATT_MX3(p0[0], p0[1], p1[0]), b = ATT_MX3(p0[2], p0[3], p1[1]); a = ATT_MX3(a, p1[2], p1[3]);
#pragma unroll
    for (int r = 4; r < 16; r += 4) { a = ATT_MX3(a, p0[r], p0[r + 1]); b = ATT_MX3(b, p0[r + 2], p0[r + 3]); a = ATT_MX3(a, p1[r], p1[r + 1]); b = ATT_MX3(b, p1[r + 2], p1[r + 3]); }
    float m = __builtin_fmaxf(a, b); auto rr = __builtin_amdgcn_permlane32_swap(__float_as_uint(m), __float_as_uint(m), false, false);
    return __builtin_fmaxf(__uint_as_float(rr[0]), __uint_as_float(rr[1])); }
#define ATT_WAIT_BAR(N) asm volatile("s_waitcnt vmcnt(" #N ") lgkmcnt(0)\n\ts_barrier" ::: "memory")
#define ATT_LBAR() asm volatile("s_waitcnt lgkmcnt(0)\n\ts_barrier" ::: "memory")
#define ATT_MFMA(a, b, c) __builtin_amdgcn_mfma_f32_32x32x16_bf16(a, b, c, 0, 0, 0)

__device__ __forceinline__ void attn_unit_pipe(int wv, int h, int qb, const bf16* Q, const bf16* __restrict__ K, const bf16* __restrict__ V, bf16* O, LAS unsigned char* lds,
                                               float lam, const float* BTAB, const float* subln_g, const unsigned* KMAX) {
    const int tid = opaque_tid(wv), lane = tid & 63, r32 = lane & 31, hi = lane >> 5;
    const int wid = __builtin_amdgcn_readfirstlane(tid >> 6), comp = wid >> 2, rg = wid & 3;
    const int q0 = qb * 128, qw0 = q0 + 32 * rg, NT = 2 * qb + 2;
    const unsigned lds0 = (unsigned)(unsigned long long)lds;
    LAS float* wsf = (LAS float*)(lds + LDS_WSF) + wid * 64;
    LAS float* bt = (LAS float*)(lds + LDS_BT);
    const unsigned kvoff = (unsigned)lane * 2048u + (unsigned)wid * 16u;
    const unsigned vvoff = (unsigned)(16 * (wid & 3) + (lane >> 2)) * 2048u + (unsigned)((wid >> 2) * 32 + (lane & 3) * 8) * 2u;
    const char* kbase = (const char*)(K + h * 128); const char* vbase = (const char*)(V + h * 128);
    const unsigned kdst = lds0 + LDS_K + wid * 1024, vdst = lds0 + LDS_V + wid * 1024;
#define ATT_RFL(x) ((unsigned)__builtin_amdgcn_readfirstlane((int)(x)))
#define DMA_K(t, so) do { const char* b_ = kbase + (size_t)(t) * 131072; glds16s<0>(kvoff, b_, ATT_RFL(kdst + (so))); glds16s<128>(kvoff, b_, ATT_RFL(kdst + (so) + 8192 - 128)); } while (0)
#define DMA_V(t, so) do { const char* b_ = vbase + (size_t)(t) * 131072; glds16s<0>(vvoff, b_, ATT_RFL(vdst + (so))); glds16s<128>(vvoff, b_, ATT_RFL(vdst + (so) + 8192 - 128)); } while (0)
#define DMA_K0(t, so) do { const char* b_ = kbase + (size_t)(t) * 131072; glds16s<0>(kvoff, b_, ATT_RFL(kdst + (so))); } while (0)
#define DMA_K1(t, so) do { const char* b_ = kbase + (size_t)(t) * 131072; glds16s<128>(kvoff, b_, ATT_RFL(kdst + (so) + 8192 - 128)); } while (0)
#define DMA_V0(t, so) do { const char* b_ = vbase + (size_t)(t) * 131072; glds16s<0>(vvoff, b_, ATT_RFL(vdst + (so))); } while (0)
#define DMA_V1(t, so) do { const char* b_ = vbase + (size_t)(t) * 131072; glds16s<128>(vvoff, b_, ATT_RFL(vdst + (so) + 8192 - 128)); } while (0)
    DMA_K(0, 0); DMA_K(1, SLOT); DMA_V(0, 0); if (NT > 2) DMA_K(2, 2 * SLOT);
    const float* bth = BTAB + h * 132;
    bf16x8 qr[4];
    float cfar;
    { const bf16* Qw = Q + (size_t)(qw0 + r32) * 1024 + h * 128 + comp * 64 + hi * 8;
#pragma unroll
      for (int d0 = 0; d0 < 4; ++d0) qr[d0] = *(const bf16x8*)(Qw + d0 * 16);
      float btv = 0.f; if (tid < 129) btv = bth[tid];
      const float bmax = bth[129], bfar = bth[130];
      const float kmx = sqrtf(__uint_as_float(KMAX[(h * 2 + comp) * 2]) + __uint_as_float(KMAX[(h * 2 + comp) * 2 + 1])) * 1.02f;
      if (tid < 129) bt[tid] = btv;
      float s = 0.f;
#pragma unroll
      for (int d0 = 0; d0 < 4; ++d0)
#pragma unroll
          for (int e2 = 0; e2 < 8; ++e2) { const float f = __builtin_bit_cast(float, (unsigned)(unsigned short)qr[d0][e2] << 16); s += f * f; }
      auto rr = __builtin_amdgcn_permlane32_swap(__float_as_uint(s), __float_as_uint(s), false, false); s = __uint_as_float(rr[0]) + __uint_as_float(rr[1]);
      cfar = bfar - (sqrtf(s) * 1.01f * kmx + bmax); }
    f32x16 cf;
#pragma unroll
    for (int r = 0; r < 16; ++r) cf[r] = cfar;
    asm volatile("" : "+v"(cf));
    const lds_cptr kp0 = (lds_cptr)(lds + LDS_K) + comp * 8192 + hi * 1024 + r32 * 16;
    const lds_cptr vp0 = (lds_cptr)(lds + LDS_V) + ((lane >> 4) & 1) * 32 + (lane & 3) * 8 + (4 * hi + ((lane & 15) >> 2)) * 64;
    float l_reg = 0.f;
    f32x16 o[4];
#pragma unroll
    for (int d0 = 0; d0 < 4; ++d0)
#pragma unroll
        for (int r = 0; r < 16; ++r) o[d0][r] = 0.f;
    bf16x8 kf[8];
    f32x16 pA0, pA1, pB0, pB1;
    u32x4 pw0, pw1, pw2, pw3;
    s16x4 vl0, vh0, vl1, vh1;
#define SBAR() __builtin_amdgcn_sched_barrier(0)
#define PIN(x) asm volatile("" : "+v"(x))
#define PKW(P, B) cvtpk(P[B], P[B + 1])
#define PAF(k) __builtin_bit_cast(bf16x8, pw##k)
#define EX(v) __builtin_amdgcn_exp2f(v)
#define ROT3() do { const int t_ = s0; s0 = s1; s1 = s2; s2 = t_; } while (0)
#define ENDW(t) do { if ((t) + 3 < NT) { ATT_WAIT_BAR(4); } else if ((t) + 1 < NT) { ATT_WAIT_BAR(2); } else { ATT_WAIT_BAR(0); } } while (0)
#define KLD(f, kp_) kf[f] = *(LAS const bf16x8*)((kp_) + ((f) >> 1) * 2048 + ((f) & 1) * 512)
#define BANDFIX(C0, C1, t) do { if (__builtin_expect(64 * (t) + 63 + 128 > qw0, 0)) { const int ln_ = opaque_tid(0);   \
        const int dq = qw0 + (ln_ & 31) - 64 * (t) - 4 * (ln_ >> 5); \
        _Pragma("unroll") for (int r = 0; r < 16; ++r) { const int d0_ = dq - ((r & 3) + 8 * (r >> 2)), d1_ = d0_ - 32; \
            const float b0 = bt[min(max(d0_, 0), 128)], b1 = bt[min(max(d1_, 0), 128)]; \
            C0[r] = d0_ < 0 ? -INFINITY : C0[r] + b0; C1[r] = d1_ < 0 ? -INFINITY : C1[r] + b1; } } } while (0)
#define VRD(j, i, vp_) do { vl##j = vtr((vp_) + ((i) & 3) * 4096 + ((i) >> 2) * 1024); vh##j = vtr((vp_) + ((i) & 3) * 4096 + ((i) >> 2) * 1024 + 512); } while (0)
#define VFR(j) (bf16x8){vl##j[0], vl##j[1], vl##j[2], vl##j[3], vh##j[0], vh##j[1], vh##j[2], vh##j[3]}
#define KSL(t) ((((t) & 3)) * SLOT)
#define GAPA(MF, A0, A1, A2, A3, W0, W1, PWX) do { MF; sacc += A0; sacc += A1; sacc += A2; sacc += A3; PIN(sacc); W0; W1; PIN(PWX); SBAR(); } while (0)
#define PHASE_A(C0, C1, P0, P1, vp_, t) do { float sacc = P0[0] + P0[1]; \
        GAPA(C0 = ATT_MFMA(kf[0], qr[0], cf), P0[2], P0[3], P0[4], P0[5],     pw0[0] = PKW(P0, 0), pw0[1] = PKW(P0, 2), pw0); \
        GAPA(C1 = ATT_MFMA(kf[1], qr[0], cf), P0[6], P0[7], P0[8], P0[9],     pw0[2] = PKW(P0, 4), pw0[3] = PKW(P0, 6), pw0); \
        if ((t) + 3 < NT) DMA_K0((t) + 3, KSL((t) + 3)); SBAR(); \
        GAPA(C0 = ATT_MFMA(kf[2], qr[1], C0), P0[10], P0[11], P0[12], P0[13], pw1[0] = PKW(P0, 8), pw1[1] = PKW(P0, 10), pw1); \
        GAPA(C1 = ATT_MFMA(kf[3], qr[1], C1), P0[14], P0[15], P1[0], P1[1],   pw1[2] = PKW(P0, 12), pw1[3] = PKW(P0, 14), pw1); \
        if ((t) + 3 < NT) DMA_K1((t) + 3, KSL((t) + 3)); SBAR(); \
        GAPA(C0 = ATT_MFMA(kf[4], qr[2], C0), P1[2], P1[3], P1[4], P1[5],     pw2[0] = PKW(P1, 0), pw2[1] = PKW(P1, 2), pw2); \
        GAPA(C1 = ATT_MFMA(kf[5], qr[2], C1), P1[6], P1[7], P1[8], P1[9],     pw2[2] = PKW(P1, 4), pw2[3] = PKW(P1, 6), pw2); \
        if ((t) + 1 < NT) DMA_V0((t) + 1, KSL((t) + 1)); SBAR(); \
        GAPA(C0 = ATT_MFMA(kf[6], qr[3], C0), P1[10], P1[11], P1[12], P1[13], pw3[0] = PKW(P1, 8), pw3[1] = PKW(P1, 10), pw3); \
        VRD(0, 0, vp_); SBAR(); \
        GAPA(C1 = ATT_MFMA(kf[7], qr[3], C1), P1[14], P1[15], 0.f, 0.f,       pw3[2] = PKW(P1, 12), pw3[3] = PKW(P1, 14), pw3); \
        if ((t) + 1 < NT) DMA_V1((t) + 1, KSL((t) + 1)); SBAR(); \
        l_reg += sacc; } while (0)
#define GAPB(i, j, jn, X, XB, DOEX, GL, vp_, kp_, N0, N1, DOSP) do { if ((i) + 1 < 16) { VRD(jn, (i) + 1, vp_); } \
        if ((GL) && ((i) & 1)) { KLD((i) >> 1, kp_); } SBAR(); \
        o[(i) & 3] = ATT_MFMA(PAF_SEL((i) >> 2), VFR(j), o[(i) & 3]); \
        if (DOEX) { X[XB] = EX(X[XB]); X[XB + 1] = EX(X[XB + 1]); PIN(X); } \
        SBAR(); } while (0)
#define PAF_SEL(k) ((k) == 0 ? PAF(0) : (k) == 1 ? PAF(1) : (k) == 2 ? PAF(2) : PAF(3))
#define PHASE_B(C0, C1, DOEX, GL, vp_, kp_, N0, N1, DOSP) do { \
        GAPB(0, 0, 1, C0, 0, DOEX, GL, vp_, kp_, N0, N1, DOSP); GAPB(1, 1, 0, C0, 2, DOEX, GL, vp_, kp_, N0, N1, DOSP); GAPB(2, 0, 1, C0, 4, DOEX, GL, vp_, kp_, N0, N1, DOSP); GAPB(3, 1, 0, C0, 6, DOEX, GL, vp_, kp_, N0, N1, DOSP); \
        GAPB(4, 0, 1, C0, 8, DOEX, GL, vp_, kp_, N0, N1, DOSP); GAPB(5, 1, 0, C0, 10, DOEX, GL, vp_, kp_, N0, N1, DOSP); GAPB(6, 0, 1, C0, 12, DOEX, GL, vp_, kp_, N0, N1, DOSP); GAPB(7, 1, 0, C0, 14, DOEX, GL, vp_, kp_, N0, N1, DOSP); \
        GAPB(8, 0, 1, C1, 0, DOEX, GL, vp_, kp_, N0, N1, DOSP); GAPB(9, 1, 0, C1, 2, DOEX, GL, vp_, kp_, N0, N1, DOSP); GAPB(10, 0, 1, C1, 4, DOEX, GL, vp_, kp_, N0, N1, DOSP); GAPB(11, 1, 0, C1, 6, DOEX, GL, vp_, kp_, N0, N1, DOSP); \
        GAPB(12, 0, 1, C1, 8, DOEX, GL, vp_, kp_, N0, N1, DOSP); GAPB(13, 1, 0, C1, 10, DOEX, GL, vp_, kp_, N0, N1, DOSP); GAPB(14, 0, 1, C1, 12, DOEX, GL, vp_, kp_, N0, N1, DOSP); GAPB(15, 1, 0, C1, 14, DOEX, GL, vp_, kp_, N0, N1, DOSP); \
        } while (0)
#define DMA_GROUP(t) do { if ((t) + 3 < NT) DMA_K((t) + 3, KSL((t) + 3)); if ((t) + 1 < NT) DMA_V((t) + 1, KSL((t) + 1)); } while (0)
#define STEP(C0, C1, P0, P1, t) do { const lds_cptr vpp = vp0 + KSL((t) - 1); const lds_cptr kpn = kp0 + KSL((t) + 1); \
        PHASE_A(C0, C1, P0, P1, vpp, t); \
        BANDFIX(C0, C1, t); \
        if (comp != 0) { ENDW(t); } \
        SBAR(); \
        PHASE_B(C0, C1, true, true, vpp, kpn, P0, P1, true); PIN(P0); PIN(P1); \
        if (comp == 0) { ENDW(t); } } while (0)
#define PACKSUM(P0, P1) do { float sacc = 0.f; _Pragma("unroll") for (int r = 0; r < 16; ++r) sacc += P0[r] + P1[r]; l_reg += sacc; \
        pw0 = (u32x4){PKW(P0, 0), PKW(P0, 2), PKW(P0, 4), PKW(P0, 6)}; pw1 = (u32x4){PKW(P0, 8), PKW(P0, 10), PKW(P0, 12), PKW(P0, 14)}; \
        pw2 = (u32x4){PKW(P1, 0), PKW(P1, 2), PKW(P1, 4), PKW(P1, 6)}; pw3 = (u32x4){PKW(P1, 8), PKW(P1, 10), PKW(P1, 12), PKW(P1, 14)}; } while (0)

    if (NT > 2) { ATT_WAIT_BAR(4); } else { ATT_WAIT_BAR(2); }
    if (comp != 0) { DMA_GROUP(0); }
    {
#pragma unroll
      for (int f = 0; f < 8; ++f) KLD(f, kp0);
      pA0 = ATT_MFMA(kf[0], qr[0], cf); pA1 = ATT_MFMA(kf[1], qr[0], cf);
#pragma unroll
      for (int d0 = 1; d0 < 4; ++d0) { pA0 = ATT_MFMA(kf[2 * d0], qr[d0], pA0); pA1 = ATT_MFMA(kf[2 * d0 + 1], qr[d0], pA1); } }
    SBAR();
    BANDFIX(pA0, pA1, 0);
    if (comp == 0) { DMA_GROUP(0); } else { ENDW(0); }
    {
#pragma unroll
        for (int r = 0; r < 16; ++r) { pA0[r] = EX(pA0[r]); pA1[r] = EX(pA1[r]); }
#pragma unroll
        for (int f = 0; f < 8; ++f) KLD(f, kp0 + KSL(1));
    }
    if (comp == 0) { ENDW(0); }
    {
        int t = 1;
        for (; t + 2 < NT; t += 2) { STEP(pB0, pB1, pA0, pA1, t); STEP(pA0, pA1, pB0, pB1, t + 1); }
        STEP(pB0, pB1, pA0, pA1, t);
        PACKSUM(pB0, pB1);
        VRD(0, 0, vp0 + KSL(NT - 1)); SBAR();
        PHASE_B(pA0, pA1, false, false, vp0 + KSL(NT - 1), kp0, pA0, pA1, false);
    }
    float l = l_reg;
    { auto rr = __builtin_amdgcn_permlane32_swap(__float_as_uint(l), __float_as_uint(l), false, false); l = __uint_as_float(rr[0]) + __uint_as_float(rr[1]); }
    if (hi == 0) wsf[32 + r32] = l;
    float rli[16];
#pragma unroll
    for (int r = 0; r < 16; ++r) rli[r] = __builtin_amdgcn_rcpf(wsf[32 + crow(r, hi)]);
    ATT_LBAR();
    LAS float* xch = (LAS float*)(lds + LDS_XCH) + rg * 4096;
    if (comp == 1) {
#pragma unroll
        for (int d0 = 0; d0 < 4; ++d0)
#pragma unroll
            for (int r = 0; r < 16; ++r) xch[(d0 * 16 + r) * 64 + lane] = o[d0][r] * rli[r] * lam;
    }
    ATT_LBAR();
    if (comp == 0) {
        float ss[16];
#pragma unroll
        for (int r = 0; r < 16; ++r) { float s_ = 0.f;
#pragma unroll
            for (int d0 = 0; d0 < 4; ++d0) { const float v = o[d0][r] * rli[r] - xch[(d0 * 16 + r) * 64 + lane]; o[d0][r] = v; s_ += v * v; }
            ss[r] = s_; }
#pragma unroll
        for (int r = 0; r < 16; ++r) {
            float v = ss[r]; v += pg8::dppf<0xB1>(v); v += pg8::dppf<0x4E>(v); v += pg8::dppf<0x141>(v); v += pg8::dppf<0x140>(v);
            auto sw = __builtin_amdgcn_permlane16_swap(__float_as_uint(v), __float_as_uint(v), false, false); ss[r] = __uint_as_float(sw[0]) + __uint_as_float(sw[1]); }
        LAS bf16* stg = (LAS bf16*)(lds + LDS_OST) + rg * 4096;
        float g4[4];
#pragma unroll
        for (int d0 = 0; d0 < 4; ++d0) g4[d0] = subln_g[d0 * 32 + r32];
#pragma unroll
        for (int r = 0; r < 16; ++r) { const float rs = 0.8f * __builtin_amdgcn_rsqf(ss[r] * (1.0f / 128.0f) + 1e-5f); const int orow = crow(r, hi);
#pragma unroll
            for (int d0 = 0; d0 < 4; ++d0) stg[orow * 128 + d0 * 32 + r32] = (bf16)f2bf(o[d0][r] * rs * g4[d0]); }
#pragma unroll
        for (int i = 0; i < 8; ++i) { const int row = i * 4 + (lane >> 4), ch = lane & 15;
            const u32x4 v = *(LAS const u32x4*)(stg + row * 128 + ch * 8);
            st16wt(O + (size_t)(qw0 + row) * 1024 + h * 128 + ch * 8, v); }
    }
    ATT_LBAR();
#undef ATT_RFL
#undef DMA_K
#undef DMA_V
#undef SBAR
#undef PIN
#undef PKW
#undef PAF
#undef EX
#undef ROT3
#undef ENDW
#undef KLD
#undef BANDFIX
#undef VRD
#undef VFR
#undef GAPA
#undef PHASE_A
#undef GAPB
#undef PAF_SEL
#undef PHASE_B
#undef STEP
#undef PACKSUM
#undef KSL
#undef DMA_GROUP
}

__device__ __forceinline__ void attn_phase(int wv, const Args& a, LAS unsigned char* lds, int blk, int G, bf16* Odst) {
    const float* BTAB = (const float*)(a.ws + WS_BTAB);
    const float lam = __builtin_bit_cast(float, __builtin_amdgcn_readfirstlane(__builtin_bit_cast(int, BTAB[8 * 132])));
    const bf16* Q = (const bf16*)(a.ws + WS_A3); const bf16* K = (const bf16*)(a.ws + WS_A4); const bf16* V = (const bf16*)(a.ws + WS_A5);
    const bool snake = (1024 % G) == 0;
    for (int j = 0;; ++j) {
        const int idx = j * G + blk; if (idx >= 1024) break;
        const int rank = (snake && (j & 1)) ? (j * G + (G - 1 - blk)) : idx;
        attn_unit_pipe(wv, rank & 7, 127 - (rank >> 3), Q, K, V, Odst, lds, lam, BTAB, a.in[I_SUBLN_G], (const unsigned*)(a.ws + WS_KMAX));
    }
}
}


__device__ __forceinline__ void peer_convert(int wv, const Args& a, int blk, int G) {
    const int tid = opaque_tid(wv), lane = tid & 63, gw = blk * 8 + (tid >> 6);
    for (int which = 0; which < 2; ++which) {
        const float* src = a.in[which ? I_PEER_V : I_PEER_U]; unsigned* dst = (unsigned*)(a.ws + (which ? WS_PV : WS_PU));
        const size_t nchunk = (size_t)16384 * 1024 / 1024, stride = (size_t)G * 8;
        for (size_t c = gw; c < nchunk; c += 2 * stride) {
            const size_t c1 = c + stride; const bool two = c1 < nchunk;
            f32x4 v[8];
#pragma unroll
            for (int j = 0; j < 4; ++j) v[j] = __builtin_nontemporal_load((const f32x4*)(src + c * 1024 + 256 * j + 4 * lane));
            if (two) {
#pragma unroll
                for (int j = 0; j < 4; ++j) v[4 + j] = __builtin_nontemporal_load((const f32x4*)(src + c1 * 1024 + 256 * j + 4 * lane)); }
#pragma unroll
            for (int j = 0; j < 4; ++j) { const f32x4 x = v[j] * 128.0f; int w = __builtin_amdgcn_cvt_pk_fp8_f32(x[0], x[1], 0, false); w = __builtin_amdgcn_cvt_pk_fp8_f32(x[2], x[3], w, true);
                dst[c * 256 + 64 * j + lane] = (unsigned)w; }
            if (two) {
#pragma unroll
                for (int j = 0; j < 4; ++j) { const f32x4 x = v[4 + j] * 128.0f; int w = __builtin_amdgcn_cvt_pk_fp8_f32(x[0], x[1], 0, false); w = __builtin_amdgcn_cvt_pk_fp8_f32(x[2], x[3], w, true);
                    dst[c1 * 256 + 64 * j + lane] = (unsigned)w; } }
        } }
}
namespace peer {
typedef float f32x2v __attribute__((ext_vector_type(2)));
template <int CTRL> __device__ __forceinline__ float dpp(float x) { return __builtin_bit_cast(float, __builtin_amdgcn_mov_dpp(__builtin_bit_cast(int, x), CTRL, 0xf, 0xf, true)); }
template <int CTRL> __device__ __forceinline__ unsigned dppu(unsigned x) { return (unsigned)__builtin_amdgcn_mov_dpp((int)x, CTRL, 0xf, 0xf, true); }
__device__ __forceinline__ unsigned half32_umax(unsigned m) {
    unsigned t = dppu<0xB1>(m); m = t > m ? t : m; t = dppu<0x4E>(m); m = t > m ? t : m; t = dppu<0x141>(m); m = t > m ? t : m; t = dppu<0x140>(m); m = t > m ? t : m;
    auto s = __builtin_amdgcn_permlane16_swap(m, m, false, false); return s[0] > s[1] ? s[0] : s[1]; }
__device__ __forceinline__ float row16_sum(float x) { x += dpp<0xB1>(x); x += dpp<0x4E>(x); x += dpp<0x141>(x); x += dpp<0x140>(x); return x; }
__device__ __forceinline__ float wsum(float x) {
    x += dpp<0xB1>(x); x += dpp<0x4E>(x); x += dpp<0x141>(x); x += dpp<0x140>(x);
    auto s = __builtin_amdgcn_permlane16_swap(__float_as_uint(x), __float_as_uint(x), false, false); x = __uint_as_float(s[0]) + __uint_as_float(s[1]);
    auto t = __builtin_amdgcn_permlane32_swap(__float_as_uint(x), __float_as_uint(x), false, false); return __uint_as_float(t[0]) + __uint_as_float(t[1]);
}
__device__ __forceinline__ void peer_phase(int wv, const Args& a, int blk, int G, float* OUTP) {
    const int tid = opaque_tid(wv), lane = tid & 63, wave = tid >> 6, hh = lane >> 5, l32 = lane & 31;
    const unsigned* TK = (const unsigned*)(a.ws + WS_TOPK); const unsigned char* PU = (const unsigned char*)(a.ws + WS_PU); const unsigned char* PVt = (const unsigned char*)(a.ws + WS_PV);
    const float* gF = a.in[I_NORM_FFN_G]; const float* gO = a.in[I_FINAL_G];
    int ci0 = 0, cj0 = 0, ci1 = 0, cj1 = 0; bool valid1 = false;
    { int p = 0;
      for (int i = 0; i < 16; ++i) for (int j = 0; j < 16; ++j) if ((i + 1) * (j + 1) <= 16) { if (p == l32) { ci0 = i; cj0 = j; } if (p == l32 + 32) { ci1 = i; cj1 = j; valid1 = true; } ++p; } }
    for (int tok = blk * 8 + wave; tok < S; tok += G * 8) {
        const unsigned short* xrow = (const unsigned short*)(a.ws + WS_A2) + (size_t)tok * D + 16 * lane;
        f32x4 xa[4];
        { const u32x4 r0 = *(const u32x4*)xrow, r1 = *(const u32x4*)(xrow + 8);
          xa[0] = (f32x4){bflo(r0.x), bfhi(r0.x), bflo(r0.y), bfhi(r0.y)}; xa[1] = (f32x4){bflo(r0.z), bfhi(r0.z), bflo(r0.w), bfhi(r0.w)};
          xa[2] = (f32x4){bflo(r1.x), bfhi(r1.x), bflo(r1.y), bfhi(r1.y)}; xa[3] = (f32x4){bflo(r1.z), bfhi(r1.z), bflo(r1.w), bfhi(r1.w)}; }
        unsigned key[4];
#pragma unroll
        for (int i = 0; i < 4; ++i) key[i] = TK[(size_t)tok * 256 + lane + 64 * i];
        float ss = 0.f;
#pragma unroll
        for (int j = 0; j < 4; ++j) ss += (xa[j][0] * xa[j][0] + xa[j][1] * xa[j][1]) + (xa[j][2] * xa[j][2] + xa[j][3] * xa[j][3]);
        ss = wsum(ss);
        const float rstd = 1.0f / sqrtf(ss * (1.0f / D) + 1e-6f);
        float hf[16];
#pragma unroll
        for (int j = 0; j < 4; ++j) { const f32x4 gg = *(const f32x4*)(gF + 16 * lane + 4 * j);
#pragma unroll
            for (int e = 0; e < 4; ++e) hf[4 * j + e] = xa[j][e] * rstd * gg[e]; }
        int ex[4]; float gw[4];
#pragma unroll
        for (int i = 0; i < 4; ++i) {
            const unsigned k = key[i];
            const float v = pg8::ord2f(k & ~0x7Fu); const int ix = 127 - (int)(k & 0x7Fu);
            const float s0 = __shfl(v, hh * 32 + ci0) + __shfl(v, hh * 32 + 16 + cj0);
            const float s1 = __shfl(v, hh * 32 + ci1) + __shfl(v, hh * 32 + 16 + cj1);
            unsigned ck0 = (pg8::f2ord(s0) & ~0xFFu) | (unsigned)(255 - (ci0 * 16 + cj0));
            unsigned ck1 = valid1 ? ((pg8::f2ord(s1) & ~0xFFu) | (unsigned)(255 - (ci1 * 16 + cj1))) : 0u;
            unsigned win = 0u;
#pragma unroll
            for (int r = 0; r < 16; ++r) {
                const unsigned m = half32_umax(ck0 > ck1 ? ck0 : ck1);
                if (l32 == r) win = m;
                if (ck0 == m) ck0 = 0u;
                if (ck1 == m) ck1 = 0u;
            }
            const float ts = pg8::ord2f(win & ~0xFFu); const int flat = 255 - (int)(win & 0xFFu);
            const float mx = __shfl(ts, hh * 32);
            const float e = (l32 < 16) ? __expf(ts - mx) : 0.f;
            const float sum = row16_sum(e);
            gw[i] = e / sum;
            const int e0 = __shfl(ix, hh * 32 + ((flat >> 4) & 15)), e1 = __shfl(ix, hh * 32 + 16 + (flat & 15));
            ex[i] = e0 * 128 + e1;
        }
        float acc[16];
#pragma unroll
        for (int j = 0; j < 16; ++j) acc[j] = 0.f;
#pragma unroll 1
        for (int b = 0; b < 16; ++b) {
            const int i = b >> 2, sl = ((b >> 1) & 1) * 32 + (b & 1) * 8;
            const int exv = i == 0 ? ex[0] : i == 1 ? ex[1] : i == 2 ? ex[2] : ex[3];
            const float gwv = i == 0 ? gw[0] : i == 1 ? gw[1] : i == 2 ? gw[2] : gw[3];
            u32x4 uu[8], vv[8];
#pragma unroll
            for (int q = 0; q < 8; ++q) { const int eid = __builtin_amdgcn_readlane(exv, sl + q); uu[q] = *(const u32x4*)(PU + (size_t)eid * 1024 + 16 * lane); vv[q] = *(const u32x4*)(PVt + (size_t)eid * 1024 + 16 * lane); }
            float d[8];
#pragma unroll
            for (int q = 0; q < 8; ++q) { float s_ = 0.f;
#pragma unroll
                for (int e = 0; e < 4; ++e) { const f32x2v lo = __builtin_amdgcn_cvt_pk_f32_fp8((int)uu[q][e], false), hi2 = __builtin_amdgcn_cvt_pk_f32_fp8((int)uu[q][e], true);
                    s_ += (lo[0] * hf[4 * e] + lo[1] * hf[4 * e + 1]) + (hi2[0] * hf[4 * e + 2] + hi2[1] * hf[4 * e + 3]); }
                d[q] = s_; }
            float z;
            { const bool b0 = lane & 1, b1 = lane & 2, b2 = lane & 4;
              float r4[4], r2[2];
#pragma unroll
              for (int q = 0; q < 4; ++q) { const float keep = b0 ? d[q + 4] : d[q], give = b0 ? d[q] : d[q + 4]; r4[q] = keep + dpp<0xB1>(give); }
#pragma unroll
              for (int q = 0; q < 2; ++q) { const float keep = b1 ? r4[q + 2] : r4[q], give = b1 ? r4[q] : r4[q + 2]; r2[q] = keep + dpp<0x4E>(give); }
              { const float keep = b2 ? r2[1] : r2[0], give = b2 ? r2[0] : r2[1];
                const float up = dpp<0x104>(give), dn = dpp<0x114>(give);
                z = keep + (b2 ? dn : up); }
              z += dpp<0x128>(z);
              auto s16 = __builtin_amdgcn_permlane16_swap(__float_as_uint(z), __float_as_uint(z), false, false); z = __uint_as_float(s16[0]) + __uint_as_float(s16[1]);
              auto s32 = __builtin_amdgcn_permlane32_swap(__float_as_uint(z), __float_as_uint(z), false, false); z = __uint_as_float(s32[0]) + __uint_as_float(s32[1]); }
            const int myq = 4 * (lane & 1) + 2 * ((lane >> 1) & 1) + ((lane >> 2) & 1);
            const float gmine = __shfl(gwv, sl + myq);
            z *= (1.0f / 128.0f);
            const float wl = gmine * 0.5f * z * (1.0f + erff(z * 0.70710678118654752f)) * (1.0f / 128.0f);
#pragma unroll
            for (int q = 0; q < 8; ++q) { const float w = __builtin_bit_cast(float, __builtin_amdgcn_readlane(__builtin_bit_cast(int, wl), ((q >> 2) & 1) | (((q >> 1) & 1) << 1) | ((q & 1) << 2)));
#pragma unroll
                for (int e = 0; e < 4; ++e) { const f32x2v lo = __builtin_amdgcn_cvt_pk_f32_fp8((int)vv[q][e], false), hi2 = __builtin_amdgcn_cvt_pk_f32_fp8((int)vv[q][e], true);
                    acc[4 * e] += w * lo[0]; acc[4 * e + 1] += w * lo[1]; acc[4 * e + 2] += w * hi2[0]; acc[4 * e + 3] += w * hi2[1]; } }
        }
        float s3 = 0.f;
#pragma unroll
        for (int j = 0; j < 4; ++j)
#pragma unroll
            for (int e = 0; e < 4; ++e) { xa[j][e] += acc[4 * j + e]; s3 += xa[j][e] * xa[j][e]; }
        s3 = wsum(s3);
        const float r3 = 1.0f / sqrtf(s3 * (1.0f / D) + 1e-6f);
        float* orow = OUTP + (size_t)tok * D + 16 * lane;
#pragma unroll
        for (int j = 0; j < 4; ++j) { const f32x4 gg = *(const f32x4*)(gO + 16 * lane + 4 * j); *(f32x4*)(orow + 4 * j) = xa[j] * r3 * gg; }
    }
}
}

#define XB_TMO      128
#define XB_XCNT(j)  (256  + 64 * (j))
#define XB_XSUB(j)  (1280 + 64 * (j))
#define XB_XGEN(j)  (2304 + 64 * (j))
#define XB_TOP      3328
#define XB_TOPGEN   3392
#define XCD_BAR_WORDS 3456
#define XB_SPIN_CAP (1u << 18)

__device__ __forceinline__ unsigned xb_ld(unsigned* p)              { return __hip_atomic_load(p, __ATOMIC_RELAXED, __HIP_MEMORY_SCOPE_AGENT); }
__device__ __forceinline__ unsigned xb_add(unsigned* p, unsigned v) { return __hip_atomic_fetch_add(p, v, __ATOMIC_RELAXED, __HIP_MEMORY_SCOPE_AGENT); }
__device__ __forceinline__ unsigned xb_xcc_id() { return (unsigned)__builtin_amdgcn_s_getreg((3 << 11) | 20) & 0xFu; }
#define XB_SPIN(cond, bar) do { unsigned _sp = 0; while (cond) { __builtin_amdgcn_s_sleep(1); \
    if ((++_sp & 255u) == 0u) { if (xb_ld(&(bar)[XB_TMO])) break; if (_sp > XB_SPIN_CAP) { atomicAdd(&(bar)[XB_TMO], 1u); break; } } } } while (0)

struct XcdBarrier {
    unsigned* bar; unsigned x;
    volatile LAS unsigned* st;
};

__device__ __forceinline__ XcdBarrier xcd_barrier_post(unsigned* bar, volatile LAS unsigned* st, int tid) {
    XcdBarrier b; b.bar = bar; b.x = xb_xcc_id(); b.st = st;
    if (tid == 0) (void)xb_add(&bar[XB_XCNT(b.x)], 1u);
    return b;
}
__device__ __forceinline__ void xcd_barrier_complete(unsigned* bar, unsigned x, unsigned& nloc, unsigned& nx) {
    const unsigned G = gridDim.x * gridDim.y * gridDim.z;
    unsigned sum, cnt, mine, sp = 0u;
    for (;;) {
        sum = 0u; cnt = 0u; mine = 0u;
#pragma unroll
        for (unsigned j = 0; j < 16; ++j) { const unsigned c = xb_ld(&bar[XB_XCNT(j)]); sum += c; cnt += (c > 0u) ? 1u : 0u; mine = (j == x) ? c : mine; }
        if (sum == G) break;
        __builtin_amdgcn_s_sleep(1);
        if ((++sp & 255u) == 0u) { if (xb_ld(&bar[XB_TMO])) break; if (sp > XB_SPIN_CAP) { atomicAdd(&bar[XB_TMO], 1u); break; } }
    }
    nloc = mine > 0u ? mine : 1u; nx = cnt > 0u ? cnt : 1u;
}

__device__ __forceinline__ void xcd_barrier(const XcdBarrier& b, int tid) {
    asm volatile("s_waitcnt vmcnt(0)" ::: "memory");
    __syncthreads();
    if (tid == 0) {
        unsigned* bar = b.bar;
        __builtin_amdgcn_s_waitcnt(0);
        unsigned nloc = b.st[0], nx = b.st[1];
        if (nloc == 0u) { xcd_barrier_complete(bar, b.x, nloc, nx); b.st[0] = nloc; b.st[1] = nx; }
        const unsigned old = xb_add(&bar[XB_XSUB(b.x)], 1u);
        const unsigned gen = old / nloc;
        if (old + 1u == (gen + 1u) * nloc) {
            __builtin_amdgcn_fence(__ATOMIC_RELEASE, "agent");
            asm volatile("s_waitcnt vmcnt(0)" ::: "memory");
            const unsigned og = xb_add(&bar[XB_TOP], 1u);
            const unsigned tg = og / nx;
            if (og + 1u == (tg + 1u) * nx) xb_add(&bar[XB_TOPGEN], 1u);
            else XB_SPIN(xb_ld(&bar[XB_TOPGEN]) == tg, bar);
            __builtin_amdgcn_fence(__ATOMIC_ACQUIRE, "agent");
            xb_add(&bar[XB_XGEN(b.x)], 1u);
            asm volatile("s_waitcnt vmcnt(0)" ::: "memory");
        } else {
            XB_SPIN(xb_ld(&bar[XB_XGEN(b.x)]) == gen, bar);
            __builtin_amdgcn_fence(__ATOMIC_ACQUIRE, "agent");
            asm volatile("s_waitcnt vmcnt(0)" ::: "memory");
        }
    }
    __syncthreads();
}

constexpr int LDS_BYTES = 147456, LDS_MISC = 139264;
__global__ void __launch_bounds__(512, 2) mk_fwd(Args a) {
    extern __shared__ __attribute__((aligned(16))) unsigned char lds_raw[];
    LAS unsigned char* lds = (LAS unsigned char*)lds_raw;
    unsigned char* ws = a.ws;
    const int G = gridDim.x, blk = blockIdx.x, wv = __builtin_amdgcn_readfirstlane(threadIdx.x >> 6);
    { const int t0 = opaque_tid(wv); if (t0 < 16) ((volatile LAS unsigned*)(lds + LDS_MISC))[t0] = 0u; }
    __syncthreads();
    XcdBarrier bar = xcd_barrier_post((unsigned*)(ws + WS_CTL), (volatile LAS unsigned*)(lds + LDS_MISC), opaque_tid(wv));
#define IN(k) (a.ph_lo <= (k) && (k) < a.ph_hi)
#define SEAM(k) do { if (IN(k) && IN((k) + 1)) xcd_barrier(bar, opaque_tid(wv)); } while (0)
    if (IN(0)) p0_prologue(wv, a, lds, blk, G);
    SEAM(0);
    if (IN(1)) {
        pg8::Gemm g{(const bf16*)(ws + WS_A0), (const bf16*)(ws + WS_WT_IN), S, NCOLS, D, D, D}; pg8::StaticOrder So; So.init(S, NCOLS, G, blk);
        pg8::EpiProj E{(const float*)(ws + WS_RSTD0), (bf16*)(ws + WS_A1), (bf16*)(ws + WS_A2), (bf16*)(ws + WS_A3), (bf16*)(ws + WS_A4), (bf16*)(ws + WS_A5), (bf16*)(ws + WS_A6), (bf16*)a.out, 0.125f * 1.4426950408889634f, (unsigned*)(ws + WS_KMAX), (PG8_LAS float*)(lds + 131072)};
        pg8::gemm_phase<pg8::EpiProj, pg8::StaticOrder, true, true>(wv, lds, g, So, E);
    }
    SEAM(1);
    if (IN(2)) { conv_phase(wv, a, blk, G);  att::attn_phase(wv, a, lds, blk, G, (bf16*)(ws + WS_A3)); }
    SEAM(2);
    if (IN(3)) {
        pg8::StaticOrder So; So.init(S, D, G, blk);
        { pg8::Gemm g{(const bf16*)(ws + WS_A1), (const bf16*)(ws + WS_WT_CONV), S, D, 2 * D, D, D};
          const pg8::Split sp{16, (long long)WS_A3 - (long long)WS_A1 - 16 * 128, (long long)WS_WT_ATTN - (long long)WS_WT_CONV - 16 * 128};
          pg8::EpiMergeK E{(const bf16*)(ws + WS_A6), (const bf16*)a.out, (bf16*)(ws + WS_A0)};
          pg8::gemm_phase<pg8::EpiMergeK, pg8::StaticOrder, true, true, true>(wv, lds, g, So, E, sp); }
    }
    SEAM(3);
    if (IN(4)) {
        cross_fold(wv, a, blk, G);
        peer_convert(wv, a, blk, G);
        pg8::Gemm g{(const bf16*)(ws + WS_A0), (const bf16*)(ws + WS_WT_MIX), S, D, D, D, D}; pg8::StaticOrder So; So.init(S, D, G, blk);
        pg8::EpiResid E{a.in[I_X], (bf16*)(ws + WS_A2), (float*)(ws + WS_SS1)};
        pg8::gemm_phase<pg8::EpiResid, pg8::StaticOrder, true, true>(wv, lds, g, So, E);
    }
    SEAM(4);
    if (IN(5)) {
        pg8::Gemm g{(const bf16*)(ws + WS_A2), (const bf16*)(ws + WS_WQK), S, D, D, D, D}; pg8::StaticOrder So; So.init(S, D, G, blk);
        pg8::EpiSoftmaxFull E{(const float*)(ws + WS_SS1), (bf16*)(ws + WS_A1), 0.0625f * 1.4426950408889634f};
        pg8::gemm_phase<pg8::EpiSoftmaxFull, pg8::StaticOrder, false, true>(wv, lds, g, So, E);
    }
    SEAM(5);
    if (IN(6)) {
        pg8::Gemm g{(const bf16*)(ws + WS_A1), (const bf16*)(ws + WS_VW), S, D, D, D, D}; pg8::StaticOrder So; So.init(S, D, G, blk);
        pg8::EpiResidB E{(bf16*)(ws + WS_A2), (float*)(ws + WS_SS2)};
        pg8::gemm_phase<pg8::EpiResidB, pg8::StaticOrder, true, true>(wv, lds, g, So, E);
    }
    SEAM(6);
    if (IN(7)) {
        pg8::StaticOrder So; So.init(S, 2048, G, blk);
        for (int i = 0;; ++i) { pg8::Unit u; if (!So.next(i, u)) break;
            { pg8::Gemm g{(const bf16*)(ws + WS_A2), (const bf16*)(ws + WS_WT_PQ), S, 2048, D, D, D}; pg8::OneUnit S1{u.pm, u.pn};
              pg8::EpiKeysTopk E{(const float*)(ws + WS_SS2), (unsigned*)(ws + WS_TOPK)};
              pg8::gemm_phase<pg8::EpiKeysTopk, pg8::OneUnit, false, true>(wv, lds, g, S1, E); }
            __syncthreads(); }
    }
    SEAM(7);
    if (IN(8)) peer::peer_phase(wv, a, blk, G, a.out);
#undef IN
#undef SEAM
}

extern "C" void kernel_launch(void* const* d_in, const int* in_sizes, int n_in, void* d_out, int out_size, void* d_ws, size_t ws_size, hipStream_t stream) {
    static int grid = 0;
    if (grid == 0) {
        if (ws_size < WS_END || n_in != 25 || out_size != S * D) { fprintf(stderr, "kernel_launch: unexpected ws_size %zu / n_in %d / out_size %d\n", ws_size, n_in, out_size); grid = -1; return; }
        if (hipFuncSetAttribute((const void*)mk_fwd, hipFuncAttributeMaxDynamicSharedMemorySize, LDS_BYTES) != hipSuccess) { fprintf(stderr, "kernel_launch: hipFuncSetAttribute failed\n"); grid = -1; return; }
        int dev = 0, cus = 0, per_cu = 0;
        if (hipGetDevice(&dev) != hipSuccess || hipDeviceGetAttribute(&cus, hipDeviceAttributeMultiprocessorCount, dev) != hipSuccess) { grid = -1; return; }
        if (hipOccupancyMaxActiveBlocksPerMultiprocessor(&per_cu, (const void*)mk_fwd, 512, LDS_BYTES) != hipSuccess || per_cu < 1) { fprintf(stderr, "kernel_launch: occupancy query says %d blocks per CU\n", per_cu); grid = -1; return; }
        grid = cus;
    }
    if (grid < 0) return;
    Args a{};
    for (int i = 0; i < 25; ++i) a.in[i] = (const float*)d_in[i];
    a.out = (float*)d_out; a.ws = (unsigned char*)d_ws; a.ph_lo = 0; a.ph_hi = 9;
    if (hipMemsetAsync(d_ws, 0, 65536, stream) != hipSuccess) { fprintf(stderr, "kernel_launch: hipMemsetAsync failed\n"); return; }
    void* kargs[] = {&a};
    hipError_t e = hipLaunchCooperativeKernel((const void*)mk_fwd, dim3(grid), dim3(512), kargs, LDS_BYTES, stream);
    if (e != hipSuccess) fprintf(stderr, "kernel_launch: cooperative launch failed: %s (grid %d)\n", hipGetErrorString(e), grid);
}
```

Before: 1.901 ms.

## Split PEER phase into staged sub-phases and overlap side work with GEMMs

Replaces the single PEER phase with several barrier-separated sub-phases (index/expert gather, partial reduction, output combine, final norm), each with XCD-aware work assignment. PEER_U fp8 conversion moves into the keys/top-k GEMM epilogue, and cross_fold, peerfold and table setup move into the projection GEMM phase on some blocks when the grid is 256. Conv vs attention order and prologue sub-task order are staggered across blocks to balance load. The aim is to hide the small serial jobs behind the large GEMMs and to use a better-suited expert-weight layout, at the cost of more grid barriers and more coupling between phases.

```diff
diff --git a/kernel.hip b/kernel.hip
--- a/kernel.hip
+++ b/kernel.hip
@@ -179,6 +179,8 @@
 constexpr size_t WS_SUBK = 31 * MiB, WS_KV = 32 * MiB, WS_SS1 = 34 * MiB, WS_SS2 = 35 * MiB;
 constexpr size_t WS_TOPK = 36 * MiB  , WS_PU = 196 * MiB  , WS_PV = 228 * MiB  ;
 constexpr size_t WS_WQK = 23 * MiB  , WS_VW = 212 * MiB  ;
+constexpr size_t WS_IDG = 52 * MiB  , WS_GW = 60 * MiB  , WS_WW = 68 * MiB  , WS_SSP = 76 * MiB  , WS_RS = 77 * MiB  , WS_PART = 132 * MiB  ;
+constexpr size_t OUT_VW = 48 * MiB  ;
 constexpr size_t WS_BTAB = 640 * 1024  ;
 constexpr size_t WS_PQS = 52 * MiB  , WS_KS = 132 * MiB  ;
 constexpr size_t WS_A0 = 36 * MiB, WS_A1 = 68 * MiB, WS_A2 = 100 * MiB, WS_A3 = 132 * MiB, WS_A4 = 164 * MiB, WS_A5 = 196 * MiB, WS_A6 = 228 * MiB, WS_END = 260 * MiB;
@@ -458,7 +460,7 @@
 }
 struct EpiKeysTopk {
     static constexpr bool PERM = true, AFTER_DRAIN = true;
-    const float* SS; unsigned* TOPK;
+    const float* SS; unsigned* TOPK; const float* CS; unsigned* CD; int cid, cstep, clim;
     __device__ __forceinline__ void fused(f32x4 (&acc)[2][2][4][2], const Unit& u, int wr, int wc, int fr0, int fq, PG8_LAS unsigned char* lds, int wid, int lane) const {
         int fr = fr0; asm volatile("" : "+v"(fr));
         const int tid = wid * 64 + lane;
@@ -476,6 +478,13 @@
                         for (int e = 0; e < 4; ++e) k[e] = (f2ord(acc[ai][bj][m][n][e] * rs) & ~0x7Fu) | (unsigned)(127 - (cw + e));
                         *(PG8_LAS u32x4*)(lds + lr * 1024 + (((col >> 2) ^ ((2 * lr + ((col >> 6) & 1)) & 15)) << 4)) = k; } }
             asm volatile("s_waitcnt lgkmcnt(0)\n\ts_barrier" ::: "memory");
+            f32x4 cva[4], cvb[4]; const int ra = cid + wid + (2 * ai) * cstep, rb = ra + cstep;
+            if (ra < clim) {
+#pragma unroll
+                for (int j = 0; j < 4; ++j) cva[j] = __builtin_nontemporal_load((const f32x4*)(CS + (size_t)ra * 1024 + 4 * lane + 256 * j)); }
+            if (rb < clim) {
+#pragma unroll
+                for (int j = 0; j < 4; ++j) cvb[j] = __builtin_nontemporal_load((const f32x4*)(CS + (size_t)rb * 1024 + 4 * lane + 256 * j)); }
             { const int j = tid & 1, rl = (tid >> 1) & 127, c = tid >> 8, sw = (2 * rl + j) & 15;
               const PG8_LAS unsigned char* src = lds + rl * 1024 + (2 * c + j) * 256;
               unsigned best[16], cur[16];
@@ -498,6 +507,14 @@
               if (j == 0) { w0 = (u32x4){best[0], best[1], best[2], best[3]}; w1 = (u32x4){best[4], best[5], best[6], best[7]}; }
               else { w0 = (u32x4){best[8], best[9], best[10], best[11]}; w1 = (u32x4){best[12], best[13], best[14], best[15]}; }
               st16wt(dst, w0); st16wt(dst + 4, w1); }
+            if (ra < clim) {
+#pragma unroll
+                for (int j = 0; j < 4; ++j) { const f32x4 x_ = cva[j] * 128.0f; int w_ = __builtin_amdgcn_cvt_pk_fp8_f32(x_[0], x_[1], 0, false); w_ = __builtin_amdgcn_cvt_pk_fp8_f32(x_[2], x_[3], w_, true);
+                    CD[((size_t)(2 * j + (lane >> 5)) * 16384 + (size_t)ra) * 32 + (lane & 31)] = (unsigned)w_; } }
+            if (rb < clim) {
+#pragma unroll
+                for (int j = 0; j < 4; ++j) { const f32x4 x_ = cvb[j] * 128.0f; int w_ = __builtin_amdgcn_cvt_pk_fp8_f32(x_[0], x_[1], 0, false); w_ = __builtin_amdgcn_cvt_pk_fp8_f32(x_[2], x_[3], w_, true);
+                    CD[((size_t)(2 * j + (lane >> 5)) * 16384 + (size_t)rb) * 32 + (lane & 31)] = (unsigned)w_; } }
             asm volatile("s_waitcnt lgkmcnt(0)\n\ts_barrier" ::: "memory");
         }
     }
@@ -611,7 +628,7 @@
     const int t = (n - 1024) >> 8, j = (n - 1024) & 255;
     return j < 128 ? 1024 + 128 * t + j : 2048 + 128 * t + (j - 128);
 }
-__device__ __forceinline__ void p0_prologue(int wv, const Args& a, LAS unsigned char* lds, int blk, int G) {
+__device__ __forceinline__ void p0_bw(int wv, const Args& a, LAS unsigned char* lds, int blk, int G) {
     const int tid = opaque_tid(wv), lane = tid & 63, wave = tid >> 6;
     unsigned char* ws = a.ws;
     LAS float* tl = (LAS float*)lds;
@@ -667,56 +684,10 @@
       }
 #undef P0_XLOAD
     }
-    { typedef short bf16x8_t __attribute__((ext_vector_type(8))); typedef float f32x16_t __attribute__((ext_vector_type(16)));
-      LAS bf16* mnb = (LAS bf16*)lds;
-      LAS float* red = (LAS float*)(lds + 32 * 1032 * 2);
-      const float* mem = a.in[I_MEM]; const float* g = a.in[I_NORM_MEM_G]; const float* Wc = a.in[I_W_CKV]; bf16* KC = (bf16*)(ws + WS_KV); bf16* VC = KC + 4 * 256 * 256;
-      const int r32 = lane & 31, kg = lane >> 5;
-      for (int wb = blk; wb < 256; wb += G) {
-          const int m0 = (wb >> 5) * 32, n0 = (wb & 31) * 64;
-          __syncthreads();
-#pragma unroll
-          for (int r = 0; r < 4; ++r) { const int rr = wave * 4 + r; const f32x4* mr = (const f32x4*)(mem + (size_t)(m0 + rr) * D) + lane; f32x4 v[4]; float s = 0.f;
-#pragma unroll
-              for (int j = 0; j < 4; ++j) { v[j] = mr[64 * j]; s += (v[j][0] * v[j][0] + v[j][1] * v[j][1]) + (v[j][2] * v[j][2] + v[j][3] * v[j][3]); }
-              s = wave_sum(s); const float rs = 1.0f / sqrtf(s * (1.0f / D) + 1e-6f);
-#pragma unroll
-              for (int j = 0; j < 4; ++j) { const f32x4 gg = ((const f32x4*)g)[lane + 64 * j]; const f32x4 y = v[j] * rs * gg; u32x2 w; w.x = pk2(y[0], y[1]); w.y = pk2(y[2], y[3]);
-                  *(LAS u32x2*)(mnb + rr * 1032 + 4 * (lane + 64 * j)) = w; } }
-          __syncthreads();
-          const int it = wave & 1, kq = wave >> 1, ncol = n0 + 32 * it + r32;
-          f32x16_t acc;
-#pragma unroll
-          for (int r = 0; r < 16; ++r) acc[r] = 0.f;
-#pragma unroll 1
-          for (int half = 0; half < 2; ++half) {
-              float wv_[8][8];
-#pragma unroll
-              for (int s = 0; s < 8; ++s)
-#pragma unroll
-                  for (int j = 0; j < 8; ++j) wv_[s][j] = Wc[(size_t)(256 * kq + 128 * half + 16 * s + 8 * kg + j) * 2048 + ncol];
-#pragma unroll
-              for (int s = 0; s < 8; ++s) {
-                  u32x4 bw; bw.x = pk2(wv_[s][0], wv_[s][1]); bw.y = pk2(wv_[s][2], wv_[s][3]); bw.z = pk2(wv_[s][4], wv_[s][5]); bw.w = pk2(wv_[s][6], wv_[s][7]);
-                  const bf16x8_t af = *(const LAS bf16x8_t*)(mnb + r32 * 1032 + 256 * kq + 128 * half + 16 * s + 8 * kg);
-                  acc = __builtin_amdgcn_mfma_f32_32x32x16_bf16(af, __builtin_bit_cast(bf16x8_t, bw), acc, 0, 0, 0); }
-          }
-#pragma unroll
-          for (int r = 0; r < 16; ++r) red[((it * 4 + kq) * 16 + r) * 64 + lane] = acc[r];
-          __syncthreads();
-          if (kq == 0) {
-#pragma unroll
-              for (int r = 0; r < 16; ++r) acc[r] = (red[((it * 4 + 0) * 16 + r) * 64 + lane] + red[((it * 4 + 1) * 16 + r) * 64 + lane]) + (red[((it * 4 + 2) * 16 + r) * 64 + lane] + red[((it * 4 + 3) * 16 + r) * 64 + lane]);
-              if (ncol < 1024) {
-#pragma unroll
-                  for (int r = 0; r < 16; ++r) KC[((size_t)(ncol >> 8) * 256 + (m0 + (r & 3) + 8 * (r >> 2) + 4 * kg)) * 256 + (ncol & 255)] = (bf16)f2bf(acc[r]);
-              } else {
-#pragma unroll
-                  for (int r = 0; r < 16; ++r) VC[((size_t)((ncol - 1024) >> 8) * 256 + (m0 + (r & 3) + 8 * (r >> 2) + 4 * kg)) * 256 + (ncol & 255)] = (bf16)f2bf(acc[r]);
-              }
-          }
-      }
-      __syncthreads(); }
+}
+__device__ __forceinline__ void p0_peerfold(int wv, const Args& a, int blk, int G) {
+    const int tid = opaque_tid(wv), lane = tid & 63, wave = tid >> 6;
+    unsigned char* ws = a.ws;
     { typedef short bf16x8_t __attribute__((ext_vector_type(8))); typedef float f32x16_t __attribute__((ext_vector_type(16)));
       const float* sk = a.in[I_SUB_KEYS]; const float* wpq = a.in[I_W_PQ]; const float* gf = a.in[I_NORM_FFN_G]; bf16* WT = (bf16*)(ws + WS_WT_PQ);
       const int r32 = lane & 31, kg = lane >> 5;
@@ -741,15 +712,84 @@
 #pragma unroll
           for (int q = 0; q < 4; ++q) { u32x2 w; w.x = pk2(acc[4 * q], acc[4 * q + 1]); w.y = pk2(acc[4 * q + 2], acc[4 * q + 3]); *(u32x2*)(dst + 8 * q) = w; }
       } }
-    if (blk == 0) { float* BT = (float*)(ws + WS_BTAB); const float* rb = a.in[I_REL_BIAS];
-        for (int i = tid; i < 8 * 132; i += 512) { const int h = i / 132, j = i - h * 132; float v = 0.f;
-            if (j < 129) { const int b = j < 128 ? (int)T5_BUCKET[j] : 31; v = (rb[b * 8 + h] - rb[31 * 8 + h]) * 1.4426950408889634f; }
-            else if (j == 129) { float m = -INFINITY; for (int b = 0; b < 32; ++b) m = fmaxf(m, rb[b * 8 + h] * 1.4426950408889634f); v = m; }
-            else if (j == 130) v = rb[31 * 8 + h] * 1.4426950408889634f;
-            BT[i] = v; }
-        if (tid == 0) { float s1 = 0.f, s2 = 0.f;
-            for (int i = 0; i < 64; ++i) { s1 += a.in[I_LQ1][i] * a.in[I_LK1][i]; s2 += a.in[I_LQ2][i] * a.in[I_LK2][i]; }
-            BT[8 * 132] = expf(s1) - expf(s2) + 0.2f; } }
+}
+__device__ __forceinline__ void p0_tables(int wv, const Args& a, int blk, int G) {
+    const int tid = opaque_tid(wv), lane = tid & 63, wave = tid >> 6;
+    unsigned char* ws = a.ws;
+    { float* BT = (float*)(ws + WS_BTAB); const float* rb = a.in[I_REL_BIAS];
+      for (int it = blk; it < 9; it += G) {
+          if (it < 8) { const int h = it;
+              if (tid < 131) { const int j = tid; float v;
+                  if (j < 129) { const int b = j < 128 ? (int)T5_BUCKET[j] : 31; v = (rb[b * 8 + h] - rb[31 * 8 + h]) * 1.4426950408889634f; }
+                  else if (j == 129) { float m[32];
+#pragma unroll
+                      for (int b = 0; b < 32; ++b) m[b] = rb[b * 8 + h];
+#pragma unroll
+                      for (int st = 16; st >= 1; st >>= 1)
+#pragma unroll
+                          for (int b = 0; b < st; ++b) m[b] = fmaxf(m[b], m[b + st]);
+                      v = m[0] * 1.4426950408889634f; }
+                  else v = rb[31 * 8 + h] * 1.4426950408889634f;
+                  BT[h * 132 + j] = v; }
+          } else if (wave == 0) {
+              const float p1 = a.in[I_LQ1][lane] * a.in[I_LK1][lane], p2 = a.in[I_LQ2][lane] * a.in[I_LK2][lane];
+              const float s1 = wave_sum(p1), s2 = wave_sum(p2);
+              if (lane == 0) BT[8 * 132] = expf(s1) - expf(s2) + 0.2f; }
+      } }
+}
+__device__ __forceinline__ void p0_small(int wv, const Args& a, LAS unsigned char* lds, int blk, int G) {
+    const int tid = opaque_tid(wv), lane = tid & 63, wave = tid >> 6;
+    unsigned char* ws = a.ws;
+    { typedef short bf16x8_t __attribute__((ext_vector_type(8))); typedef float f32x16_t __attribute__((ext_vector_type(16)));
+      LAS bf16* mnb = (LAS bf16*)lds;
+      LAS float* red = (LAS float*)(lds + 32 * 1032 * 2);
+      const float* mem = a.in[I_MEM]; const float* g = a.in[I_NORM_MEM_G]; const float* Wc = a.in[I_W_CKV]; bf16* KC = (bf16*)(ws + WS_KV); bf16* VC = KC + 4 * 256 * 256;
+      const int r32 = lane & 31, kg = lane >> 5;
+      for (int wb = blk; wb < 256; wb += G) {
+          const int m0 = (wb >> 5) * 32, n0 = (wb & 31) * 64;
+          __syncthreads();
+#pragma unroll
+          for (int r = 0; r < 4; ++r) { const int rr = wave * 4 + r; const f32x4* mr = (const f32x4*)(mem + (size_t)(m0 + rr) * D) + lane; f32x4 v[4]; float s = 0.f;
+#pragma unroll
+              for (int j = 0; j < 4; ++j) { v[j] = mr[64 * j]; s += (v[j][0] * v[j][0] + v[j][1] * v[j][1]) + (v[j][2] * v[j][2] + v[j][3] * v[j][3]); }
+              s = wave_sum(s); const float rs = 1.0f / sqrtf(s * (1.0f / D) + 1e-6f);
+#pragma unroll
+              for (int j = 0; j < 4; ++j) { const f32x4 gg = ((const f32x4*)g)[lane + 64 * j]; const f32x4 y = v[j] * rs * gg; u32x2 w; w.x = pk2(y[0], y[1]); w.y = pk2(y[2], y[3]);
+                  *(LAS u32x2*)(mnb + rr * 1032 + 4 * (lane + 64 * j)) = w; } }
+          __syncthreads();
+          const int it = wave & 1, kq = wave >> 1, ncol = n0 + 32 * it + r32;
+          f32x16_t acc;
+#pragma unroll
+          for (int r = 0; r < 16; ++r) acc[r] = 0.f;
+#pragma unroll 1
+          for (int half = 0; half < 2; ++half) {
+              float wv_[8][8];
+#pragma unroll
+              for (int s = 0; s < 8; ++s)
+#pragma unroll
+                  for (int j = 0; j < 8; ++j) wv_[s][j] = Wc[(size_t)(256 * kq + 128 * half + 16 * s + 8 * kg + j) * 2048 + ncol];
+#pragma unroll
+              for (int s = 0; s < 8; ++s) {
+                  u32x4 bw; bw.x = pk2(wv_[s][0], wv_[s][1]); bw.y = pk2(wv_[s][2], wv_[s][3]); bw.z = pk2(wv_[s][4], wv_[s][5]); bw.w = pk2(wv_[s][6], wv_[s][7]);
+                  const bf16x8_t af = *(const LAS bf16x8_t*)(mnb + r32 * 1032 + 256 * kq + 128 * half + 16 * s + 8 * kg);
+                  acc = __builtin_amdgcn_mfma_f32_32x32x16_bf16(af, __builtin_bit_cast(bf16x8_t, bw), acc, 0, 0, 0); }
+          }
+#pragma unroll
+          for (int r = 0; r < 16; ++r) red[((it * 4 + kq) * 16 + r) * 64 + lane] = acc[r];
+          __syncthreads();
+          if (kq == 0) {
+#pragma unroll
+              for (int r = 0; r < 16; ++r) acc[r] = (red[((it * 4 + 0) * 16 + r) * 64 + lane] + red[((it * 4 + 1) * 16 + r) * 64 + lane]) + (red[((it * 4 + 2) * 16 + r) * 64 + lane] + red[((it * 4 + 3) * 16 + r) * 64 + lane]);
+              if (ncol < 1024) {
+#pragma unroll
+                  for (int r = 0; r < 16; ++r) KC[((size_t)(ncol >> 8) * 256 + (m0 + (r & 3) + 8 * (r >> 2) + 4 * kg)) * 256 + (ncol & 255)] = (bf16)f2bf(acc[r]);
+              } else {
+#pragma unroll
+                  for (int r = 0; r < 16; ++r) VC[((size_t)((ncol - 1024) >> 8) * 256 + (m0 + (r & 3) + 8 * (r >> 2) + 4 * kg)) * 256 + (ncol & 255)] = (bf16)f2bf(acc[r]);
+              }
+          }
+      }
+      __syncthreads(); }
 }
 
 __device__ __forceinline__ void cross_fold(int wv, const Args& a, int blk, int G) {
@@ -786,7 +826,7 @@
             for (int s = 0; s < 16; ++s) { av[s] = *(const u32x4*)(ap + 16 * s); bv[s] = *(const u32x4*)(bp + 16 * s); }
 #pragma unroll
             for (int s = 0; s < 16; ++s) acc = __builtin_amdgcn_mfma_f32_32x32x16_bf16(__builtin_bit_cast(bf16x8_t, av[s]), __builtin_bit_cast(bf16x8_t, bv[s]), acc, 0, 0, 0);
-            dst = (bf16*)(a.ws + WS_VW) + (size_t)(nt * 32 + r32) * 1024 + h * 256 + mt * 32 + 4 * kg;
+            dst = (bf16*)((unsigned char*)a.out + OUT_VW) + (size_t)(nt * 32 + r32) * 1024 + h * 256 + mt * 32 + 4 * kg;
         }
 #pragma unroll
         for (int q = 0; q < 4; ++q) { u32x2 w; w.x = pk2(acc[4 * q], acc[4 * q + 1]); w.y = pk2(acc[4 * q + 2], acc[4 * q + 3]); *(u32x2*)(dst + 8 * q) = w; }
@@ -1080,17 +1120,24 @@
                 for (int j = 0; j < 4; ++j) v[4 + j] = __builtin_nontemporal_load((const f32x4*)(src + c1 * 1024 + 256 * j + 4 * lane)); }
 #pragma unroll
             for (int j = 0; j < 4; ++j) { const f32x4 x = v[j] * 128.0f; int w = __builtin_amdgcn_cvt_pk_fp8_f32(x[0], x[1], 0, false); w = __builtin_amdgcn_cvt_pk_fp8_f32(x[2], x[3], w, true);
-                dst[c * 256 + 64 * j + lane] = (unsigned)w; }
+                dst[((size_t)(2 * j + (lane >> 5)) * 16384 + c) * 32 + (lane & 31)] = (unsigned)w; }
             if (two) {
 #pragma unroll
                 for (int j = 0; j < 4; ++j) { const f32x4 x = v[4 + j] * 128.0f; int w = __builtin_amdgcn_cvt_pk_fp8_f32(x[0], x[1], 0, false); w = __builtin_amdgcn_cvt_pk_fp8_f32(x[2], x[3], w, true);
-                    dst[c1 * 256 + 64 * j + lane] = (unsigned)w; } }
+                    dst[((size_t)(2 * j + (lane >> 5)) * 16384 + c1) * 32 + (lane & 31)] = (unsigned)w; } }
         } }
 }
 namespace peer {
 typedef float f32x2v __attribute__((ext_vector_type(2)));
 template <int CTRL> __device__ __forceinline__ float dpp(float x) { return __builtin_bit_cast(float, __builtin_amdgcn_mov_dpp(__builtin_bit_cast(int, x), CTRL, 0xf, 0xf, true)); }
 template <int CTRL> __device__ __forceinline__ unsigned dppu(unsigned x) { return (unsigned)__builtin_amdgcn_mov_dpp((int)x, CTRL, 0xf, 0xf, true); }
+template <int J> __device__ __forceinline__ unsigned shx(unsigned x, int lane) {
+    if constexpr (J == 1) return dppu<0xB1>(x);
+    else if constexpr (J == 2) return dppu<0x4E>(x);
+    else if constexpr (J == 4) { const unsigned up = dppu<0x104>(x), dn = dppu<0x114>(x); return (lane & 4) ? dn : up; }
+    else if constexpr (J == 8) return dppu<0x128>(x);
+    else { auto s = __builtin_amdgcn_permlane16_swap(x, x, false, false); return (lane & 16) ? s[0] : s[1]; }
+}
 __device__ __forceinline__ unsigned half32_umax(unsigned m) {
     unsigned t = dppu<0xB1>(m); m = t > m ? t : m; t = dppu<0x4E>(m); m = t > m ? t : m; t = dppu<0x141>(m); m = t > m ? t : m; t = dppu<0x140>(m); m = t > m ? t : m;
     auto s = __builtin_amdgcn_permlane16_swap(m, m, false, false); return s[0] > s[1] ? s[0] : s[1]; }
@@ -1099,6 +1146,220 @@
     x += dpp<0xB1>(x); x += dpp<0x4E>(x); x += dpp<0x141>(x); x += dpp<0x140>(x);
     auto s = __builtin_amdgcn_permlane16_swap(__float_as_uint(x), __float_as_uint(x), false, false); x = __uint_as_float(s[0]) + __uint_as_float(s[1]);
     auto t = __builtin_amdgcn_permlane32_swap(__float_as_uint(x), __float_as_uint(x), false, false); return __uint_as_float(t[0]) + __uint_as_float(t[1]);
+}
+__device__ __forceinline__ void peer_p0(int wv, const Args& a, int blk, int G, int pre) {
+    const int tid = opaque_tid(wv), lane = tid & 63, wave = tid >> 6, hh = lane >> 5, l32 = lane & 31;
+    const unsigned* TK = (const unsigned*)(a.ws + WS_TOPK); const unsigned char* PU = (const unsigned char*)(a.ws + WS_PU); const unsigned char* PVt = (const unsigned char*)(a.ws + WS_PV);
+    const float* gF = a.in[I_NORM_FFN_G]; const float* gO = a.in[I_FINAL_G];
+    int ci0 = 0, cj0 = 0, ci1 = 0, cj1 = 0; bool valid1 = false;
+    { int p = 0;
+      for (int i = 0; i < 16; ++i) for (int j = 0; j < 16; ++j) if ((i + 1) * (j + 1) <= 16) { if (p == l32) { ci0 = i; cj0 = j; } if (p == l32 + 32) { ci1 = i; cj1 = j; valid1 = true; } ++p; } }
+    const int gwv = blk * 8 + wave, nwv = G * 8; int crow = pre + gwv;
+#define P0_CLOAD(DST, id_) do { const float* s_ = a.in[((id_) >> 14) ? I_PEER_V : I_PEER_U] + (size_t)((id_) & 16383) * 1024 + 4 * lane; \
+        _Pragma("unroll") for (int j = 0; j < 4; ++j) DST[j] = __builtin_nontemporal_load((const f32x4*)(s_ + 256 * j)); } while (0)
+#define P0_CSTORE(SRC, id_) do { unsigned* d_ = (unsigned*)(a.ws + (((id_) >> 14) ? WS_PV : WS_PU)); const size_t c_ = (size_t)((id_) & 16383); \
+        _Pragma("unroll") for (int j = 0; j < 4; ++j) { const f32x4 x_ = SRC[j] * 128.0f; int w_ = __builtin_amdgcn_cvt_pk_fp8_f32(x_[0], x_[1], 0, false); w_ = __builtin_amdgcn_cvt_pk_fp8_f32(x_[2], x_[3], w_, true); \
+            d_[((size_t)(2 * j + (lane >> 5)) * 16384 + c_) * 32 + (lane & 31)] = (unsigned)w_; } } while (0)
+    unsigned keyn[4];
+    if (blk * 8 + wave < S) {
+#pragma unroll
+        for (int i = 0; i < 4; ++i) keyn[i] = TK[(size_t)(blk * 8 + wave) * 256 + lane + 64 * i]; }
+    for (int tok = blk * 8 + wave; tok < S; tok += G * 8) {
+        f32x4 cva[4], cvb[4]; const int ca = crow, cb = pre ? 32768 : crow + nwv; crow += pre ? nwv : 2 * nwv;
+        unsigned key[4];
+#pragma unroll
+        for (int i = 0; i < 4; ++i) key[i] = keyn[i];
+        if (tok + G * 8 < S) {
+#pragma unroll
+            for (int i = 0; i < 4; ++i) keyn[i] = TK[(size_t)(tok + G * 8) * 256 + lane + 64 * i]; }
+        const f32x4* sp = (const f32x4*)((const float*)(a.ws + WS_SS2) + (size_t)tok * 16); const f32x4 sq0 = sp[0], sq1 = sp[1], sq2 = sp[2], sq3 = sp[3];
+        if (ca < 32768) P0_CLOAD(cva, ca);
+        if (cb < 32768) P0_CLOAD(cvb, cb);
+        int ex[4]; float gw[4];
+#pragma unroll
+        for (int i = 0; i < 4; ++i) {
+            const unsigned k = key[i];
+            const float v = pg8::ord2f(k & ~0x7Fu); const int ix = 127 - (int)(k & 0x7Fu);
+            const float s0 = __shfl(v, hh * 32 + ci0) + __shfl(v, hh * 32 + 16 + cj0);
+            const float s1 = __shfl(v, hh * 32 + ci1) + __shfl(v, hh * 32 + 16 + cj1);
+            unsigned ck0 = (pg8::f2ord(s0) & ~0xFFu) | (unsigned)(255 - (ci0 * 16 + cj0));
+            unsigned ck1 = valid1 ? ((pg8::f2ord(s1) & ~0xFFu) | (unsigned)(255 - (ci1 * 16 + cj1))) : 0u;
+#define P0_CX(J, K) do { const bool low_ = (l32 & (J)) == 0; \
+                { const unsigned pr = shx<J>(ck0, lane); const bool up_ = (K) >= 64 ? true : (K) == 32 ? true : ((l32 & (K)) == 0); const unsigned hi_ = ck0 > pr ? ck0 : pr, lo_ = ck0 > pr ? pr : ck0; ck0 = (up_ == low_) ? hi_ : lo_; } \
+                { const unsigned pr = shx<J>(ck1, lane); const bool up_ = (K) >= 64 ? true : (K) == 32 ? false : ((l32 & (K)) == 0); const unsigned hi_ = ck1 > pr ? ck1 : pr, lo_ = ck1 > pr ? pr : ck1; ck1 = (up_ == low_) ? hi_ : lo_; } } while (0)
+            P0_CX(1, 2);
+            P0_CX(2, 4); P0_CX(1, 4);
+            P0_CX(4, 8); P0_CX(2, 8); P0_CX(1, 8);
+            P0_CX(8, 16); P0_CX(4, 16); P0_CX(2, 16); P0_CX(1, 16);
+            P0_CX(16, 32); P0_CX(8, 32); P0_CX(4, 32); P0_CX(2, 32); P0_CX(1, 32);
+            { const unsigned hi_ = ck0 > ck1 ? ck0 : ck1, lo_ = ck0 > ck1 ? ck1 : ck0; ck0 = hi_; ck1 = lo_; }
+            P0_CX(16, 64); P0_CX(8, 64); P0_CX(4, 64); P0_CX(2, 64); P0_CX(1, 64);
+#undef P0_CX
+            const unsigned win = ck0;
+            const float ts = pg8::ord2f(win & ~0xFFu); const int flat = 255 - (int)(win & 0xFFu);
+            const float mx = __shfl(ts, hh * 32);
+            const float e = (l32 < 16) ? __expf(ts - mx) : 0.f;
+            const float sum = row16_sum(e);
+            gw[i] = e / sum;
+            const int e0 = __shfl(ix, hh * 32 + ((flat >> 4) & 15)), e1 = __shfl(ix, hh * 32 + 16 + (flat & 15));
+            ex[i] = e0 * 128 + e1;
+        }
+        if (l32 < 16) {
+#pragma unroll
+            for (int i = 0; i < 4; ++i) { const int q_ = (2 * i + hh) * 16 + l32; const size_t o_ = (size_t)tok * 128 + q_;
+                ((unsigned short*)(a.ws + WS_IDG))[(size_t)tok * 128 + (q_ & 7) * 16 + (q_ >> 3)] = (unsigned short)ex[i];
+                ((float*)(a.ws + WS_GW))[o_] = gw[i]; } }
+        { const f32x4 s4 = (sq0 + sq1) + (sq2 + sq3); const float rstd = 1.0f / sqrtf(((s4[0] + s4[1]) + (s4[2] + s4[3])) * (1.0f / D) + 1e-6f);
+          if (lane == 0) ((float*)(a.ws + WS_RS))[tok] = rstd; }
+        if (ca < 32768) P0_CSTORE(cva, ca);
+        if (cb < 32768) P0_CSTORE(cvb, cb);
+    }
+    for (; crow < 32768; crow += nwv) { f32x4 cva[4]; P0_CLOAD(cva, crow); P0_CSTORE(cva, crow); }
+#undef P0_CLOAD
+#undef P0_CSTORE
+}
+__device__ __forceinline__ f32x2v fp8lo(unsigned w) { return __builtin_amdgcn_cvt_pk_f32_fp8((int)w, false); }
+__device__ __forceinline__ f32x2v fp8hi(unsigned w) { return __builtin_amdgcn_cvt_pk_f32_fp8((int)w, true); }
+__device__ __forceinline__ void peer_pa(int wv, const Args& a, int j, int r0, int nw) {
+    const int tid = opaque_tid(wv), lane = tid & 63, wave = tid >> 6, p = lane >> 3, c = lane & 7;
+    const int w0 = r0 + wave;
+    const unsigned char* PUs = (const unsigned char*)(a.ws + WS_PU) + (size_t)j * (16384 * 128) + c * 16;
+    const unsigned short* IDH = (const unsigned short*)(a.ws + WS_IDG); const float* RS = (const float*)(a.ws + WS_RS); unsigned short* PART = (unsigned short*)(a.ws + WS_PART);
+    const unsigned short* XB = (const unsigned short*)(a.ws + WS_A2);
+    if (w0 >= nw) return;
+    float gc[16];
+#pragma unroll
+    for (int e = 0; e < 16; ++e) gc[e] = a.in[I_NORM_FFN_G][128 * j + 16 * c + e];
+#define PA_GATHER(DST, EID) do { _Pragma("unroll") for (int q = 0; q < 16; ++q) { const unsigned w_ = EID[q >> 3][(q >> 1) & 3]; DST[q] = *(const u32x4*)(PUs + (size_t)((q & 1) ? (w_ >> 16) : (w_ & 0xffffu)) * 128); } } while (0)
+#define PA_TOKEN(SRC, X0, X1, RSV, t_) do { f32x2v hp[8]; \
+        hp[0] = (f32x2v){bflo(X0.x) * RSV * gc[0], bfhi(X0.x) * RSV * gc[1]};   hp[1] = (f32x2v){bflo(X0.y) * RSV * gc[2], bfhi(X0.y) * RSV * gc[3]}; \
+        hp[2] = (f32x2v){bflo(X0.z) * RSV * gc[4], bfhi(X0.z) * RSV * gc[5]};   hp[3] = (f32x2v){bflo(X0.w) * RSV * gc[6], bfhi(X0.w) * RSV * gc[7]}; \
+        hp[4] = (f32x2v){bflo(X1.x) * RSV * gc[8], bfhi(X1.x) * RSV * gc[9]};   hp[5] = (f32x2v){bflo(X1.y) * RSV * gc[10], bfhi(X1.y) * RSV * gc[11]}; \
+        hp[6] = (f32x2v){bflo(X1.z) * RSV * gc[12], bfhi(X1.z) * RSV * gc[13]}; hp[7] = (f32x2v){bflo(X1.w) * RSV * gc[14], bfhi(X1.w) * RSV * gc[15]}; \
+        float dd[16]; \
+        _Pragma("unroll") for (int q = 0; q < 16; ++q) { \
+            f32x2v s2 = fp8lo(SRC[q].x) * hp[0]; \
+            s2 = __builtin_elementwise_fma(fp8hi(SRC[q].x), hp[1], s2); s2 = __builtin_elementwise_fma(fp8lo(SRC[q].y), hp[2], s2); s2 = __builtin_elementwise_fma(fp8hi(SRC[q].y), hp[3], s2); \
+            s2 = __builtin_elementwise_fma(fp8lo(SRC[q].z), hp[4], s2); s2 = __builtin_elementwise_fma(fp8hi(SRC[q].z), hp[5], s2); \
+            s2 = __builtin_elementwise_fma(fp8lo(SRC[q].w), hp[6], s2); s2 = __builtin_elementwise_fma(fp8hi(SRC[q].w), hp[7], s2); \
+            dd[q] = s2[0] + s2[1]; } \
+          \
+        float r8[8], r4[4], r2[2]; \
+        _Pragma("unroll") for (int k = 0; k < 8; ++k) { const float keep = b0 ? dd[k + 8] : dd[k], give = b0 ? dd[k] : dd[k + 8]; r8[k] = keep + dpp<0xB1>(give); } \
+        _Pragma("unroll") for (int k = 0; k < 4; ++k) { const float keep = b1 ? r8[k + 4] : r8[k], give = b1 ? r8[k] : r8[k + 4]; r4[k] = keep + dpp<0x4E>(give); } \
+        _Pragma("unroll") for (int k = 0; k < 2; ++k) { const float keep = b2 ? r4[k + 2] : r4[k], give = b2 ? r4[k] : r4[k + 2]; \
+            const float up = dpp<0x104>(give), dn = dpp<0x114>(give); r2[k] = keep + (b2 ? dn : up); } \
+        unsigned short* pp = PART + ((size_t)(t_) * 8 + j) * 128 + p; pp[8 * itb] = (unsigned short)f2bf(r2[0]); pp[8 * (itb + 1)] = (unsigned short)f2bf(r2[1]); } while (0)
+    const bool b0 = c & 1, b1 = c & 2, b2 = c & 4; const int itb = 8 * (c & 1) + 4 * ((c >> 1) & 1) + 2 * (c >> 2);
+#define PA_LOADX(X0, X1, RSV, t_) do { const unsigned short* xp_ = XB + (size_t)(t_) * D + 128 * j + 16 * c; X0 = *(const u32x4*)xp_; X1 = *(const u32x4*)(xp_ + 8); RSV = RS[t_]; } while (0)
+#define PA_LOADI(EID, t_) do { const u32x4* ip_ = (const u32x4*)(IDH + (size_t)(t_) * 128 + p * 16); EID[0] = ip_[0]; EID[1] = ip_[1]; } while (0)
+    u32x4 eid[2]; u32x4 xa0, xa1, xb0, xb1; float rsa, rsb; u32x4 ga[16], gb[16];
+    PA_LOADI(eid, w0); PA_LOADX(xa0, xa1, rsa, w0);
+    PA_GATHER(ga, eid);
+    if (w0 + nw < S) PA_LOADI(eid, w0 + nw);
+    for (int tok = w0; tok < S; tok += 2 * nw) {
+        const int t1 = tok + nw, t2 = tok + 2 * nw, t3 = tok + 3 * nw;
+        if (t1 < S) { PA_GATHER(gb, eid); PA_LOADX(xb0, xb1, rsb, t1); }
+        if (t2 < S) PA_LOADI(eid, t2);
+        PA_TOKEN(ga, xa0, xa1, rsa, tok);
+        if (t1 < S) {
+            if (t2 < S) { PA_GATHER(ga, eid); PA_LOADX(xa0, xa1, rsa, t2); }
+            if (t3 < S) PA_LOADI(eid, t3);
+            PA_TOKEN(gb, xb0, xb1, rsb, t1); }
+    }
+#undef PA_LOADX
+#undef PA_LOADI
+#undef PA_GATHER
+#undef PA_TOKEN
+}
+__device__ __forceinline__ void peer_pa2(int wv, const Args& a, int blk, int G) {
+    const int tid = opaque_tid(wv);
+    const unsigned* PART = (const unsigned*)(a.ws + WS_PART); const f32x2v* GW = (const f32x2v*)(a.ws + WS_GW); f32x2v* WW = (f32x2v*)(a.ws + WS_WW);
+    for (size_t i = (size_t)blk * 512 + tid; i < (size_t)S * 64; i += (size_t)G * 512) {
+        const size_t tok = i >> 6; const int q2 = (int)(i & 63); const unsigned* pp = PART + tok * 512 + q2;
+        unsigned w[8];
+#pragma unroll
+        for (int k = 0; k < 8; ++k) w[k] = pp[64 * k];
+        float z0 = ((bflo(w[0]) + bflo(w[1])) + (bflo(w[2]) + bflo(w[3]))) + ((bflo(w[4]) + bflo(w[5])) + (bflo(w[6]) + bflo(w[7])));
+        float z1 = ((bfhi(w[0]) + bfhi(w[1])) + (bfhi(w[2]) + bfhi(w[3]))) + ((bfhi(w[4]) + bfhi(w[5])) + (bfhi(w[6]) + bfhi(w[7])));
+        z0 *= (1.0f / 128.0f); z1 *= (1.0f / 128.0f);
+        const f32x2v g = GW[i];
+        WW[i] = (f32x2v){g[0] * 0.5f * z0 * (1.0f + erff(z0 * 0.70710678118654752f)) * (1.0f / 128.0f), g[1] * 0.5f * z1 * (1.0f + erff(z1 * 0.70710678118654752f)) * (1.0f / 128.0f)};
+    }
+}
+__device__ __forceinline__ void peer_pb(int wv, const Args& a, int j, int r0, int nw, float* OUTP) {
+    const int tid = opaque_tid(wv), lane = tid & 63, wave = tid >> 6, p = lane >> 3, c = lane & 7;
+    const int w0 = r0 + wave;
+    const unsigned char* PVs = (const unsigned char*)(a.ws + WS_PV) + (size_t)j * (16384 * 128) + c * 16;
+    const unsigned short* IDH = (const unsigned short*)(a.ws + WS_IDG); const float* WW = (const float*)(a.ws + WS_WW); float* SSP = (float*)(a.ws + WS_SSP);
+    const unsigned short* XB = (const unsigned short*)(a.ws + WS_A2);
+    if (w0 >= nw) return;
+    const bool b3 = lane & 8, b4 = lane & 16, b5 = lane & 32;
+    const int cidx = 128 * j + 16 * c + (b3 ? 8 : 0) + (b4 ? 4 : 0) + (b5 ? 2 : 0);
+#define PB_LOADI(EID, t_) do { const u32x4* ip_ = (const u32x4*)(IDH + (size_t)(t_) * 128 + p * 16); EID[0] = ip_[0]; EID[1] = ip_[1]; } while (0)
+#define PB_LOADW(WQ, XP, t_) do { _Pragma("unroll") for (int it = 0; it < 16; ++it) WQ[it] = WW[(size_t)(t_) * 128 + 8 * it + p]; XP = *(const unsigned*)(XB + (size_t)(t_) * D + cidx); } while (0)
+#define PB_GATHER(DST, EID) do { _Pragma("unroll") for (int q = 0; q < 16; ++q) { const unsigned w_ = EID[q >> 3][(q >> 1) & 3]; DST[q] = *(const u32x4*)(PVs + (size_t)((q & 1) ? (w_ >> 16) : (w_ & 0xffffu)) * 128); } } while (0)
+#define PB_TOKEN(SRC, WQ, XP, t_) do { f32x2v acc[8]; \
+        _Pragma("unroll") for (int e2 = 0; e2 < 8; ++e2) acc[e2] = (f32x2v){0.f, 0.f}; \
+        _Pragma("unroll") for (int q = 0; q < 16; ++q) { const float w = WQ[q]; const f32x2v w2 = {w, w}; \
+            acc[0] = __builtin_elementwise_fma(fp8lo(SRC[q].x), w2, acc[0]); acc[1] = __builtin_elementwise_fma(fp8hi(SRC[q].x), w2, acc[1]); \
+            acc[2] = __builtin_elementwise_fma(fp8lo(SRC[q].y), w2, acc[2]); acc[3] = __builtin_elementwise_fma(fp8hi(SRC[q].y), w2, acc[3]); \
+            acc[4] = __builtin_elementwise_fma(fp8lo(SRC[q].z), w2, acc[4]); acc[5] = __builtin_elementwise_fma(fp8hi(SRC[q].z), w2, acc[5]); \
+            acc[6] = __builtin_elementwise_fma(fp8lo(SRC[q].w), w2, acc[6]); acc[7] = __builtin_elementwise_fma(fp8hi(SRC[q].w), w2, acc[7]); } \
+        float r8[8], r4[4], r2[2]; \
+        _Pragma("unroll") for (int k = 0; k < 8; ++k) { const float lo_ = acc[k >> 1][k & 1], hi_ = acc[4 + (k >> 1)][k & 1]; \
+            const float keep = b3 ? hi_ : lo_, give = b3 ? lo_ : hi_; r8[k] = keep + dpp<0x128>(give); }                                      \
+        _Pragma("unroll") for (int k = 0; k < 4; ++k) { const float keep = b4 ? r8[k + 4] : r8[k], give = b4 ? r8[k] : r8[k + 4]; \
+            auto sw = __builtin_amdgcn_permlane16_swap(__float_as_uint(give), __float_as_uint(give), false, false);                          \
+            r4[k] = keep + __uint_as_float(b4 ? sw[0] : sw[1]); } \
+        _Pragma("unroll") for (int k = 0; k < 2; ++k) { const float keep = b5 ? r4[k + 2] : r4[k], give = b5 ? r4[k] : r4[k + 2]; \
+            auto sw = __builtin_amdgcn_permlane32_swap(__float_as_uint(give), __float_as_uint(give), false, false);                          \
+            r2[k] = keep + __uint_as_float(b5 ? sw[0] : sw[1]); } \
+        const float y0 = r2[0] + bflo(XP), y1 = r2[1] + bfhi(XP); \
+        const float ss = wsum(y0 * y0 + y1 * y1); \
+        *(f32x2v*)(OUTP + (size_t)(t_) * D + cidx) = (f32x2v){y0, y1}; \
+        if (lane == 0) SSP[(size_t)(t_) * 8 + j] = ss; } while (0)
+    u32x4 eid[2]; float wqa[16], wqb[16]; unsigned xpa, xpb; u32x4 ga[16], gb[16];
+    PB_LOADI(eid, w0); PB_LOADW(wqa, xpa, w0);
+    PB_GATHER(ga, eid);
+    if (w0 + nw < S) PB_LOADI(eid, w0 + nw);
+    for (int tok = w0; tok < S; tok += 2 * nw) {
+        const int t1 = tok + nw, t2 = tok + 2 * nw, t3 = tok + 3 * nw;
+        if (t1 < S) { PB_GATHER(gb, eid); PB_LOADW(wqb, xpb, t1); }
+        if (t2 < S) PB_LOADI(eid, t2);
+        PB_TOKEN(ga, wqa, xpa, tok);
+        if (t1 < S) {
+            if (t2 < S) { PB_GATHER(ga, eid); PB_LOADW(wqa, xpa, t2); }
+            if (t3 < S) PB_LOADI(eid, t3);
+            PB_TOKEN(gb, wqb, xpb, t1); }
+    }
+#undef PB_LOADI
+#undef PB_LOADW
+#undef PB_GATHER
+#undef PB_TOKEN
+}
+__device__ __forceinline__ void peer_pc(int wv, const Args& a, int blk, int G, float* OUTP) {
+    const int tid = opaque_tid(wv), lane = tid & 63, wave = tid >> 6;
+    const float* SSP = (const float*)(a.ws + WS_SSP); const float* gO = a.in[I_FINAL_G];
+    f32x4 gg[4];
+#pragma unroll
+    for (int q = 0; q < 4; ++q) gg[q] = *(const f32x4*)(gO + 16 * lane + 4 * q);
+    f32x4 xa[4], xn[4], s0, s1, s0n, s1n; int tok = blk * 8 + wave;
+#define PC_LOAD(X, A0, A1, t_) do { const float* r_ = OUTP + (size_t)(t_) * D + 16 * lane; _Pragma("unroll") for (int q = 0; q < 4; ++q) X[q] = *(const f32x4*)(r_ + 4 * q); \
+        A0 = *(const f32x4*)(SSP + (size_t)(t_) * 8); A1 = *(const f32x4*)(SSP + (size_t)(t_) * 8 + 4); } while (0)
+    if (tok < S) PC_LOAD(xa, s0, s1, tok);
+    for (; tok < S; tok += G * 8) {
+        if (tok + G * 8 < S) PC_LOAD(xn, s0n, s1n, tok + G * 8);
+        float* orow = OUTP + (size_t)tok * D + 16 * lane;
+        const float s3 = ((s0[0] + s0[1]) + (s0[2] + s0[3])) + ((s1[0] + s1[1]) + (s1[2] + s1[3]));
+        const float r3 = 1.0f / sqrtf(s3 * (1.0f / D) + 1e-6f);
+#pragma unroll
+        for (int q = 0; q < 4; ++q) *(f32x4*)(orow + 4 * q) = xa[q] * r3 * gg[q];
+#pragma unroll
+        for (int q = 0; q < 4; ++q) xa[q] = xn[q];
+        s0 = s0n; s1 = s1n;
+    }
+#undef PC_LOAD
 }
 __device__ __forceinline__ void peer_phase(int wv, const Args& a, int blk, int G, float* OUTP) {
     const int tid = opaque_tid(wv), lane = tid & 63, wave = tid >> 6, hh = lane >> 5, l32 = lane & 31;
@@ -1228,7 +1489,7 @@
 
 __device__ __forceinline__ XcdBarrier xcd_barrier_post(unsigned* bar, volatile LAS unsigned* st, int tid) {
     XcdBarrier b; b.bar = bar; b.x = xb_xcc_id(); b.st = st;
-    if (tid == 0) (void)xb_add(&bar[XB_XCNT(b.x)], 1u);
+    if (tid == 0) { const unsigned rk = xb_add(&bar[XB_XCNT(b.x)], 1u); st[6] = rk; st[7] = b.x; }
     return b;
 }
 __device__ __forceinline__ void xcd_barrier_complete(unsigned* bar, unsigned x, unsigned& nloc, unsigned& nx) {
@@ -1285,15 +1546,24 @@
     XcdBarrier bar = xcd_barrier_post((unsigned*)(ws + WS_CTL), (volatile LAS unsigned*)(lds + LDS_MISC), opaque_tid(wv));
 #define IN(k) (a.ph_lo <= (k) && (k) < a.ph_hi)
 #define SEAM(k) do { if (IN(k) && IN((k) + 1)) xcd_barrier(bar, opaque_tid(wv)); } while (0)
-    if (IN(0)) p0_prologue(wv, a, lds, blk, G);
+    if (IN(0)) { const bool smallfirst = ((blk >> 3) & 1) != 0;
+        if (smallfirst) p0_small(wv, a, lds, blk, G);
+        p0_bw(wv, a, lds, blk, G);
+        if (!smallfirst) p0_small(wv, a, lds, blk, G);
+        if (G != 256) { p0_peerfold(wv, a, blk, G); p0_tables(wv, a, blk, G); } }
     SEAM(0);
     if (IN(1)) {
         pg8::Gemm g{(const bf16*)(ws + WS_A0), (const bf16*)(ws + WS_WT_IN), S, NCOLS, D, D, D}; pg8::StaticOrder So; So.init(S, NCOLS, G, blk);
         pg8::EpiProj E{(const float*)(ws + WS_RSTD0), (bf16*)(ws + WS_A1), (bf16*)(ws + WS_A2), (bf16*)(ws + WS_A3), (bf16*)(ws + WS_A4), (bf16*)(ws + WS_A5), (bf16*)(ws + WS_A6), (bf16*)a.out, 0.125f * 1.4426950408889634f, (unsigned*)(ws + WS_KMAX), (PG8_LAS float*)(lds + 131072)};
+        if (G == 256 && ((blk >> 3) & 1)) cross_fold(wv, a, (blk >> 4) * 8 + (blk & 7), 128);
         pg8::gemm_phase<pg8::EpiProj, pg8::StaticOrder, true, true>(wv, lds, g, So, E);
+        if (G == 256 && !((blk >> 3) & 1)) { __syncthreads(); p0_peerfold(wv, a, (blk >> 4) * 8 + (blk & 7), 128); p0_tables(wv, a, (blk >> 4) * 8 + (blk & 7), 128); }
     }
     SEAM(1);
-    if (IN(2)) { conv_phase(wv, a, blk, G);  att::attn_phase(wv, a, lds, blk, G, (bf16*)(ws + WS_A3)); }
+    if (IN(2)) { const bool convfirst = ((blk >> 3) & 1) == 0;
+        if (convfirst) conv_phase(wv, a, blk, G);
+        att::attn_phase(wv, a, lds, blk, G, (bf16*)(ws + WS_A3));
+        if (!convfirst) conv_phase(wv, a, blk, G); }
     SEAM(2);
     if (IN(3)) {
         pg8::StaticOrder So; So.init(S, D, G, blk);
@@ -1304,8 +1574,7 @@
     }
     SEAM(3);
     if (IN(4)) {
-        cross_fold(wv, a, blk, G);
-        peer_convert(wv, a, blk, G);
+        if (G != 256) cross_fold(wv, a, blk, G);
         pg8::Gemm g{(const bf16*)(ws + WS_A0), (const bf16*)(ws + WS_WT_MIX), S, D, D, D, D}; pg8::StaticOrder So; So.init(S, D, G, blk);
         pg8::EpiResid E{a.in[I_X], (bf16*)(ws + WS_A2), (float*)(ws + WS_SS1)};
         pg8::gemm_phase<pg8::EpiResid, pg8::StaticOrder, true, true>(wv, lds, g, So, E);
@@ -1318,7 +1587,7 @@
     }
     SEAM(5);
     if (IN(6)) {
-        pg8::Gemm g{(const bf16*)(ws + WS_A1), (const bf16*)(ws + WS_VW), S, D, D, D, D}; pg8::StaticOrder So; So.init(S, D, G, blk);
+        pg8::Gemm g{(const bf16*)(ws + WS_A1), (const bf16*)((const unsigned char*)a.out + OUT_VW), S, D, D, D, D}; pg8::StaticOrder So; So.init(S, D, G, blk);
         pg8::EpiResidB E{(bf16*)(ws + WS_A2), (float*)(ws + WS_SS2)};
         pg8::gemm_phase<pg8::EpiResidB, pg8::StaticOrder, true, true>(wv, lds, g, So, E);
     }
@@ -1327,12 +1596,30 @@
         pg8::StaticOrder So; So.init(S, 2048, G, blk);
         for (int i = 0;; ++i) { pg8::Unit u; if (!So.next(i, u)) break;
             { pg8::Gemm g{(const bf16*)(ws + WS_A2), (const bf16*)(ws + WS_WT_PQ), S, 2048, D, D, D}; pg8::OneUnit S1{u.pm, u.pn};
-              pg8::EpiKeysTopk E{(const float*)(ws + WS_SS2), (unsigned*)(ws + WS_TOPK)};
+              pg8::EpiKeysTopk E{(const float*)(ws + WS_SS2), (unsigned*)(ws + WS_TOPK), a.in[I_PEER_U], (unsigned*)(ws + WS_PU), (i * 4 * G + blk) * 8, G * 8, G == 256 ? 16384 : 0};
               pg8::gemm_phase<pg8::EpiKeysTopk, pg8::OneUnit, false, true>(wv, lds, g, S1, E); }
             __syncthreads(); }
     }
     SEAM(7);
-    if (IN(8)) peer::peer_phase(wv, a, blk, G, a.out);
+    if (IN(8)) peer::peer_p0(wv, a, blk, G, G == 256 ? 16384 : 0);
+    SEAM(8);
+    int pj = blk & 7, pr0 = (blk >> 3) * 8, pnw = (G >> 3) * 8;
+    if (IN(9) || IN(11)) { unsigned cn[16]; bool phys = true;
+#pragma unroll
+        for (int q = 0; q < 16; ++q) { cn[q] = xb_ld(&bar.bar[XB_XCNT(q)]); phys = phys && ((q < 8) == (cn[q] > 0u)); }
+        unsigned tot = 0u;
+#pragma unroll
+        for (int q = 0; q < 8; ++q) tot += cn[q];
+        phys = phys && tot == (unsigned)G;
+        if (phys) { const unsigned x_ = bar.st[7] & 7u; pj = (int)x_; pr0 = (int)bar.st[6] * 8; pnw = (int)cn[x_] * 8;
+            pj = __builtin_amdgcn_readfirstlane(pj); pr0 = __builtin_amdgcn_readfirstlane(pr0); pnw = __builtin_amdgcn_readfirstlane(pnw); } }
+    if (IN(9)) peer::peer_pa(wv, a, pj, pr0, pnw);
+    SEAM(9);
+    if (IN(10)) peer::peer_pa2(wv, a, blk, G);
+    SEAM(10);
+    if (IN(11)) peer::peer_pb(wv, a, pj, pr0, pnw, a.out);
+    SEAM(11);
+    if (IN(12)) peer::peer_pc(wv, a, blk, G, a.out);
 #undef IN
 #undef SEAM
 }
@@ -1350,7 +1637,7 @@
     if (grid < 0) return;
     Args a{};
     for (int i = 0; i < 25; ++i) a.in[i] = (const float*)d_in[i];
-    a.out = (float*)d_out; a.ws = (unsigned char*)d_ws; a.ph_lo = 0; a.ph_hi = 9;
+    a.out = (float*)d_out; a.ws = (unsigned char*)d_ws; a.ph_lo = 0; a.ph_hi = 13;
     if (hipMemsetAsync(d_ws, 0, 65536, stream) != hipSuccess) { fprintf(stderr, "kernel_launch: hipMemsetAsync failed\n"); return; }
     void* kargs[] = {&a};
     hipError_t e = hipLaunchCooperativeKernel((const void*)mk_fwd, dim3(grid), dim3(512), kargs, LDS_BYTES, stream);
```

After: 1.761 ms. 7.4% less time.
